# Kernel optimization log

Measured on AMD Instinct MI355X. Metric: run time of the kernel, lower is better.

## Reference

```python
"""One layer of a hybrid autoregressive decoder trunk with parallel head groups (Hymba-style).

The mixing width (= D_MODEL) is split into two head groups that read the same RMS-normalised input
through ONE combined input projection and write through ONE output projection:
  * group A: HGRN2 gated linear recurrence with state expansion (16 heads, key/forget dim 128, value dim 128),
    evaluated in chunkwise form, with a learned layer-indexed forget-gate lower bound and a swish output gate;
  * group B: chunked causal gMLP spatial gating (16 channel groups of 128), u * (W_s norm(v) + b) with a
    lower-triangular 128x128 position-mixing matrix per group inside chunks of 128 positions.
Sandwich RMSNorm around both sub-layers, dense SwiGLU channel mixer, and a sigmoid-gated per-layer input
embedding added after the channel mixer.

Inputs:  x (BATCH, SEQ, D_MODEL) float32, p (DEPTH, BATCH, SEQ, 256) float32, plus per-layer weights.
Output:  (BATCH, SEQ, D_MODEL).
"""
import jax, jax.numpy as jnp
from jax import lax

D_MODEL = 4096
BATCH = 4
SEQ = 4096
DEPTH = 1

MIX_WIDTH = D_MODEL
HEAD_DIM = 128
A_WIDTH = MIX_WIDTH // 2
A_HEADS = A_WIDTH // HEAD_DIM
A_KEY_DIM = 128
A_KEY_WIDTH = A_HEADS * A_KEY_DIM
B_WIDTH = MIX_WIDTH - A_WIDTH
B_GROUP_DIM = 128
B_GROUPS = B_WIDTH // B_GROUP_DIM
GMLP_CHUNK = 128
GLA_CHUNK = 64
IN_COLS = 2 * A_KEY_WIDTH + 2 * A_WIDTH + 2 * B_WIDTH
D_FF = ((8 * D_MODEL + 3 * 256 - 1) // (3 * 256)) * 256
PLE_DIM = 256
EPS = 1e-6


def _rmsnorm(x, w):
    xf = x.astype(jnp.float32)
    y = xf * lax.rsqrt(jnp.mean(xf * xf, axis=-1, keepdims=True) + EPS)
    return (y * w.astype(jnp.float32)).astype(x.dtype)


def _hgrn2(q, f_pre, i_in, g, lb, norm_w):
    bsz, t, _ = q.shape
    n = t // GLA_CHUNK
    f32 = jnp.float32
    lbf = lb.astype(f32)
    qf = jax.nn.silu(q.astype(f32))
    f = lbf + (1.0 - lbf) * jax.nn.sigmoid(f_pre.astype(f32))
    kf = 1.0 - f
    logf = jnp.log(jnp.maximum(f, 1e-30))

    def to_chunks(a, d):
        return a.reshape(bsz, n, GLA_CHUNK, A_HEADS, d).transpose(1, 0, 3, 2, 4)

    qc = to_chunks(qf, A_KEY_DIM)
    kc = to_chunks(kf, A_KEY_DIM)
    vc = to_chunks(i_in.astype(f32), HEAD_DIM)
    bc = jnp.cumsum(to_chunks(logf, A_KEY_DIM), axis=3)
    causal = jnp.tril(jnp.ones((GLA_CHUNK, GLA_CHUNK), dtype=bool))[:, :, None]

    def step(state, inp):
        q_c, k_c, v_c, b_c = inp
        inter = jnp.einsum('bhtk,bhkv->bhtv', q_c * jnp.exp(b_c), state)
        diff = b_c[:, :, :, None, :] - b_c[:, :, None, :, :]
        decay = jnp.exp(jnp.where(causal, diff, -jnp.inf))
        scores = jnp.einsum('bhtk,bhsk,bhtsk->bhts', q_c, k_c, decay)
        intra = jnp.einsum('bhts,bhsv->bhtv', scores, v_c)
        b_end = b_c[:, :, -1:, :]
        new_state = (jnp.exp(b_end[:, :, 0, :])[..., None] * state
                     + jnp.einsum('bhsk,bhsv->bhkv', k_c * jnp.exp(b_end - b_c), v_c))
        return new_state, inter + intra

    s0 = jnp.zeros((bsz, A_HEADS, A_KEY_DIM, HEAD_DIM), f32)
    _, o = lax.scan(step, s0, (qc, kc, vc, bc))
    o = o.transpose(1, 0, 3, 2, 4).reshape(bsz, t, A_HEADS, HEAD_DIM)
    o = o * lax.rsqrt(jnp.mean(o * o, axis=-1, keepdims=True) + EPS)
    o = o.reshape(bsz, t, A_WIDTH) * norm_w.astype(f32) * jax.nn.silu(g.astype(f32))
    return o.astype(q.dtype)


def _gmlp(u, v, ln_w, ln_b, w_s, b_s):
    bsz, t, _ = u.shape
    n = t // GMLP_CHUNK
    f32 = jnp.float32
    uf = jax.nn.gelu(u.astype(f32), approximate=False)
    vf = jax.nn.gelu(v.astype(f32), approximate=False)
    mu = jnp.mean(vf, axis=-1, keepdims=True)
    var = jnp.mean(jnp.square(vf - mu), axis=-1, keepdims=True)
    vf = (vf - mu) * lax.rsqrt(var + EPS) * ln_w.astype(f32) + ln_b.astype(f32)
    vc = vf.reshape(bsz, n, GMLP_CHUNK, B_GROUPS, B_GROUP_DIM)
    tril = jnp.tril(jnp.ones((GMLP_CHUNK, GMLP_CHUNK), f32))
    w = w_s.astype(f32) * tril
    z = jnp.einsum('gts,bnsgd->bntgd', w, vc) + b_s.astype(f32).T[None, None, :, :, None]
    return (uf * z.reshape(bsz, t, B_WIDTH)).astype(u.dtype)


def setup_inputs(seed: int = 0) -> dict:
    key = jax.random.key(seed)
    ks = jax.random.split(key, 20)
    nrm = jax.random.normal
    f32 = jnp.float32

    def gain(k, shape):
        return 1.0 + 0.01 * nrm(k, shape, f32)

    return {
        "x": nrm(ks[0], (BATCH, SEQ, D_MODEL), f32),
        "p": nrm(ks[1], (DEPTH, BATCH, SEQ, PLE_DIM), f32),
        "pre_mix_w": gain(ks[2], (DEPTH, D_MODEL)),
        "w_in": nrm(ks[3], (DEPTH, D_MODEL, IN_COLS), f32) * D_MODEL ** -0.5,
        "lb_param": nrm(ks[4], (DEPTH + 1, A_KEY_WIDTH), f32) * 0.5,
        "a_norm_w": gain(ks[5], (DEPTH, A_WIDTH)),
        "gmlp_ln_w": gain(ks[6], (DEPTH, B_WIDTH)),
        "gmlp_ln_b": 0.01 * nrm(ks[7], (DEPTH, B_WIDTH), f32),
        "w_spatial": nrm(ks[8], (DEPTH, B_GROUPS, GMLP_CHUNK, GMLP_CHUNK), f32) * GMLP_CHUNK ** -0.5,
        "b_spatial": gain(ks[9], (DEPTH, B_GROUPS, GMLP_CHUNK)),
        "w_out": nrm(ks[10], (DEPTH, MIX_WIDTH, D_MODEL), f32) * MIX_WIDTH ** -0.5,
        "post_mix_w": gain(ks[11], (DEPTH, D_MODEL)),
        "pre_ffn_w": gain(ks[12], (DEPTH, D_MODEL)),
        "w_gate": nrm(ks[13], (DEPTH, D_MODEL, D_FF), f32) * D_MODEL ** -0.5,
        "w_up": nrm(ks[14], (DEPTH, D_MODEL, D_FF), f32) * D_MODEL ** -0.5,
        "w_down": nrm(ks[15], (DEPTH, D_FF, D_MODEL), f32) * D_FF ** -0.5,
        "post_ffn_w": gain(ks[16], (DEPTH, D_MODEL)),
        "w_ple": nrm(ks[17], (DEPTH, PLE_DIM, D_MODEL), f32) * PLE_DIM ** -0.5,
        "w_ple_gate": nrm(ks[18], (DEPTH, D_MODEL, D_MODEL), f32) * D_MODEL ** -0.5,
        "post_ple_w": gain(ks[19], (DEPTH, D_MODEL)),
    }


def reference(x, p, pre_mix_w, w_in, lb_param, a_norm_w, gmlp_ln_w, gmlp_ln_b, w_spatial, b_spatial,
              w_out, post_mix_w, pre_ffn_w, w_gate, w_up, w_down, post_ffn_w, w_ple, w_ple_gate, post_ple_w):
    lower_bounds = jnp.cumsum(jax.nn.softmax(lb_param.astype(jnp.float32), axis=0), axis=0)
    splits = [A_KEY_WIDTH,
              2 * A_KEY_WIDTH,
              2 * A_KEY_WIDTH + A_WIDTH,
              2 * A_KEY_WIDTH + 2 * A_WIDTH,
              2 * A_KEY_WIDTH + 2 * A_WIDTH + B_WIDTH]
    for l in range(DEPTH):
        h = _rmsnorm(x, pre_mix_w[l])
        proj = h @ w_in[l]
        q, f_pre, i_in, g, u, v = jnp.split(proj, splits, axis=-1)
        a_out = _hgrn2(q, f_pre, i_in, g, lower_bounds[l], a_norm_w[l])
        b_out = _gmlp(u, v, gmlp_ln_w[l], gmlp_ln_b[l], w_spatial[l], b_spatial[l])
        mix = jnp.concatenate([a_out, b_out], axis=-1) @ w_out[l]
        x = x + _rmsnorm(mix, post_mix_w[l])
        h = _rmsnorm(x, pre_ffn_w[l])
        ff = (jax.nn.silu(h @ w_gate[l]) * (h @ w_up[l])) @ w_down[l]
        x = x + _rmsnorm(ff, post_ffn_w[l])
        gate = jax.nn.sigmoid(x @ w_ple_gate[l])
        x = x + _rmsnorm((p[l] @ w_ple[l]) * gate, post_ple_w[l])
    return x
```

## Files before the change

### kernel.hip

```cpp
#include <hip/hip_runtime.h>
#include <cstdio>
#include <cstdint>
namespace pg8 {
#define PG8_LAS __attribute__((address_space(3)))
typedef unsigned short bf16_t;
typedef short bf16x8 __attribute__((ext_vector_type(8)));
typedef float f32x4 __attribute__((ext_vector_type(4)));
typedef unsigned u32x4 __attribute__((ext_vector_type(4)));
constexpr int BM = 256, BK = 64, HALF = 128, HTB = HALF * BK * 2  , STAGE_BYTES = 8 * HTB, NXCD = 8, WGM = 8;

__host__ __device__ __forceinline__ int lds_byte(int r, int c) { const int st = (r >> 4) * 2 + (c >> 5), rr = r & 15, cc = c & 31, ob = rr * 64 + cc * 2; return st * 1024 + (ob ^ (((ob >> 9) & 1) << 5)); }
__host__ __device__ __forceinline__ void stage_rc(int b, int& R, int& C) { const int st = b / 1024, sb = b % 1024, swz = sb ^ (((sb >> 9) & 1) << 5); R = (st >> 1) * 16 + swz / 64; C = (st & 1) * 32 + (swz % 64) / 2; }
__host__ __device__ __forceinline__ int perm32(int rho) { const int n = rho >> 4, i = rho & 15; return 8 * (i >> 2) + 4 * n + (i & 3); }

struct Unit { int pm, pn; };
struct Gemm { const bf16_t* A; const bf16_t* Bt; int M, N, K; };

struct StaticOrder {
    int nM, nN, nwg, G, c;
    __host__ __device__ void init(int M, int N, int G_, int c_) { nM = M / BM; nN = N / BM; nwg = nM * nN; G = G_; c = c_; }
    __host__ __device__ bool next(int i, Unit& u) const {
        const long L = (long)i * G + c; if (L >= nwg) return false;
        int wgid = (int)L; { const int q = nwg / NXCD, r = nwg % NXCD, xcd = wgid % NXCD, off = wgid / NXCD; wgid = (xcd < r ? xcd * (q + 1) : r * (q + 1) + (xcd - r) * q) + off; }
        const int nig = WGM * nN, gid = wgid / nig, fm = gid * WGM, gsz = (nM - fm) < WGM ? (nM - fm) : WGM;
        u.pm = fm + ((wgid % nig) % gsz); u.pn = (wgid % nig) / gsz; return true;
    }
    __device__ __forceinline__ void a_ready(const Unit&) const {}
    __device__ __forceinline__ void done(const Unit&) const {}
};

__device__ __forceinline__ unsigned cvt_pk_bf16(float lo, float hi) { unsigned r; asm volatile("v_cvt_pk_bf16_f32 %0, %1, %2" : "=v"(r) : "v"(lo), "v"(hi)); return r; }
typedef float f32x2 __attribute__((ext_vector_type(2)));
__device__ __forceinline__ f32x2 gelu_pk(f32x2 v) {
    const f32x2 av = __builtin_elementwise_abs(v), d = av * 0.2316418882f + 1.0f;
    f32x2 t; t.x = __builtin_amdgcn_rcpf(d.x); t.y = __builtin_amdgcn_rcpf(d.y);
    f32x2 q = t * 0.5307027145f + (-0.7265760135f); q = q * t + 0.7107068705f; q = q * t + (-0.142248368f); q = q * t + 0.127414796f; q = q * t;
    const f32x2 s = (v * v) * (-0.72134752044f);
    f32x2 e; e.x = __builtin_amdgcn_exp2f(s.x); e.y = __builtin_amdgcn_exp2f(s.y);
    const f32x2 m = v * (q * e), r = v - m;
    f32x2 o; o.x = v.x < 0.f ? m.x : r.x; o.y = v.y < 0.f ? m.y : r.y; return o;
}

template <int ACT  > struct EpiBf16 {
    static constexpr bool PERM = true, AFTER_DRAIN = false; static_assert(ACT == 0 || ACT == 1, "EpiBf16: ACT is 0 (none) or 1 (gelu_pk)");
    bf16_t* O; int ldc; const float* bias; int split_cols; size_t split_stride; float scale0;
    __device__ __forceinline__ void operator()(const f32x4 (&acc)[2][2][4][2], const Unit& u, int wr, int wc, int fr, int fq) const {
        const int row0 = u.pm * BM + wr * 64 + fr; int colt = u.pn * BM; bf16_t* base = O;
        float sc = 1.f; if (split_cols) { const int t = colt / split_cols; base += (size_t)t * split_stride; colt -= t * split_cols; if (t == 0) sc = scale0; }
        const int col0 = colt + wc * 32 + 8 * fq, bcol0 = u.pn * BM + wc * 32 + 8 * fq;
        f32x4 bv[2][2];
#pragma unroll
        for (int bj = 0; bj < 2; ++bj)
#pragma unroll
            for (int n = 0; n < 2; ++n) bv[bj][n] = bias ? *(const f32x4*)(bias + bcol0 + bj * HALF + 4 * n) : (f32x4){0.f, 0.f, 0.f, 0.f};
#pragma unroll
        for (int ai = 0; ai < 2; ++ai)
#pragma unroll
            for (int m = 0; m < 4; ++m) { bf16_t* rowp = base + (size_t)(row0 + ai * HALF + m * 16) * ldc + col0;
#pragma unroll
                for (int bj = 0; bj < 2; ++bj) { f32x4 v0 = acc[ai][bj][m][0] + bv[bj][0], v1 = acc[ai][bj][m][1] + bv[bj][1];
                    if (ACT == 1) { f32x2 a = gelu_pk((f32x2){v0[0], v0[1]}), b = gelu_pk((f32x2){v0[2], v0[3]}), c = gelu_pk((f32x2){v1[0], v1[1]}), d = gelu_pk((f32x2){v1[2], v1[3]});
                        v0 = (f32x4){a.x, a.y, b.x, b.y}; v1 = (f32x4){c.x, c.y, d.x, d.y}; }
                    v0 = v0 * sc; v1 = v1 * sc; u32x4 w; w.x = cvt_pk_bf16(v0[0], v0[1]); w.y = cvt_pk_bf16(v0[2], v0[3]); w.z = cvt_pk_bf16(v1[0], v1[1]); w.w = cvt_pk_bf16(v1[2], v1[3]);
                    *(u32x4*)(rowp + bj * HALF) = w; } }
    }
};
__device__ __forceinline__ float fast_sigmoid(float x) { return __builtin_amdgcn_rcpf(1.0f + __builtin_amdgcn_exp2f(-1.44269504089f * x)); }
struct EpiSwiGLU {
    static constexpr bool PERM = true, AFTER_DRAIN = false;
    bf16_t* O; int ldc;
    __device__ __forceinline__ void operator()(const f32x4 (&acc)[2][2][4][2], const Unit& u, int wr, int wc, int fr, int fq) const {
        const int row0 = u.pm * BM + wr * 64 + fr, col0 = u.pn * HALF + wc * 32 + 8 * fq;
#pragma unroll
        for (int ai = 0; ai < 2; ++ai)
#pragma unroll
            for (int m = 0; m < 4; ++m) { bf16_t* rowp = O + (size_t)(row0 + ai * HALF + m * 16) * ldc + col0;
                float h[8];
#pragma unroll
                for (int n = 0; n < 2; ++n)
#pragma unroll
                    for (int j = 0; j < 4; ++j) { const float g = acc[ai][0][m][n][j], up = acc[ai][1][m][n][j]; h[4 * n + j] = g * fast_sigmoid(g) * up; }
                u32x4 w; w.x = cvt_pk_bf16(h[0], h[1]); w.y = cvt_pk_bf16(h[2], h[3]); w.z = cvt_pk_bf16(h[4], h[5]); w.w = cvt_pk_bf16(h[6], h[7]);
                *(u32x4*)rowp = w; }
    }
};
struct EpiPleGate {
    static constexpr bool PERM = true, AFTER_DRAIN = false;
    bf16_t* T; int ldc;
    __device__ __forceinline__ void operator()(const f32x4 (&acc)[2][2][4][2], const Unit& u, int wr, int wc, int fr, int fq) const {
        const int row0 = u.pm * BM + wr * 64 + fr, col0 = u.pn * BM + wc * 32 + 8 * fq;
#pragma unroll
        for (int ai = 0; ai < 2; ++ai)
#pragma unroll
            for (int m = 0; m < 4; ++m) { bf16_t* rowp = T + (size_t)(row0 + ai * HALF + m * 16) * ldc + col0;
#pragma unroll
                for (int bj = 0; bj < 2; ++bj) { const u32x4 pw = *(const u32x4*)(rowp + bj * HALF);
                    float o[8];
#pragma unroll
                    for (int n = 0; n < 2; ++n)
#pragma unroll
                        for (int j = 0; j < 4; ++j) { const unsigned word = pw[2 * n + (j >> 1)]; const float pv = __uint_as_float((j & 1) ? (word & 0xffff0000u) : (word << 16));
                            o[4 * n + j] = pv * fast_sigmoid(acc[ai][bj][m][n][j]); }
                    u32x4 w; w.x = cvt_pk_bf16(o[0], o[1]); w.y = cvt_pk_bf16(o[2], o[3]); w.z = cvt_pk_bf16(o[4], o[5]); w.w = cvt_pk_bf16(o[6], o[7]);
                    *(u32x4*)(rowp + bj * HALF) = w; } }
    }
};
template <class Epi, class Sched, bool ALIGN_EPI = false, bool SP2 = false>
__device__ __forceinline__ void gemm_phase(PG8_LAS unsigned char* lds, const Gemm g, const Sched& S, const Epi& E) {
    int tid_o = threadIdx.x; asm volatile("" : "+v"(tid_o));
    const int tid = tid_o, wid = __builtin_amdgcn_readfirstlane(tid >> 6), lane = tid & 63, wr = wid >> 2, wc = wid & 3, fr = lane & 15, fq = lane >> 4;
    const int K = g.K, nt = K / BK;
    unsigned voffA[2], voffB[2];
#pragma unroll
    for (int i = 0; i < 2; ++i) { int R, C; stage_rc(tid * 16 + i * 8192, R, C); const int Rb = Epi::PERM ? ((R & ~31) + perm32(R & 31)) : R;
        voffA[i] = (unsigned)(R * K + C) * 2u; voffB[i] = (unsigned)(Rb * K + C) * 2u; }
    const size_t kstep = (size_t)(BK * 2);
    const size_t hstep = (size_t)HALF * K * 2;
    const size_t tstep = 2 * hstep;
    const unsigned ldsw = (unsigned)wid * 1024u;
    const int aoff = lds_byte(wr * 64 + fr, fq * 8), boff = lds_byte(wc * 32 + fr, fq * 8);
#define PG8_SA(b, h) (((b) * 2 + (h)) * HTB)
#define PG8_SB(b, h) ((4 + (b) * 2 + (h)) * HTB)
#define PG8_STAGE(bufoff, gbase, voff) do { _Pragma("unroll") for (int _i = 0; _i < 2; ++_i) \
        __builtin_amdgcn_global_load_lds((const unsigned*)((const char*)(gbase) + (voff)[_i]), (PG8_LAS unsigned*)(lds + (bufoff) + ldsw + _i * 8192), 16, 0, 0); } while (0)
#define PG8_LDA(dst, b, h) do { _Pragma("unroll") for (int m = 0; m < 4; ++m) _Pragma("unroll") for (int k = 0; k < 2; ++k) dst[m][k] = *(const PG8_LAS bf16x8*)(lds + PG8_SA(b, h) + aoff + m * 2048 + k * 1024); } while (0)
#define PG8_LDB(dst, b, h) do { _Pragma("unroll") for (int n = 0; n < 2; ++n) _Pragma("unroll") for (int k = 0; k < 2; ++k) dst[n][k] = *(const PG8_LAS bf16x8*)(lds + PG8_SB(b, h) + boff + n * 2048 + k * 1024); } while (0)
#define PG8_MMA(ai, bj, At, Bt) do { __builtin_amdgcn_s_setprio(1); _Pragma("unroll") for (int m = 0; m < 4; ++m) _Pragma("unroll") for (int n = 0; n < 2; ++n) _Pragma("unroll") for (int k = 0; k < 2; ++k) \
        acc[ai][bj][m][n] = __builtin_amdgcn_mfma_f32_16x16x32_bf16(Bt[n][k], At[m][k], acc[ai][bj][m][n], 0, 0, 0); __builtin_amdgcn_s_setprio(0); } while (0)
#define PG8_WAIT_V(n) asm volatile("s_waitcnt vmcnt(" #n ")" ::: "memory")
#define PG8_WAIT_L(n) asm volatile("s_waitcnt lgkmcnt(" #n ")" ::: "memory")
#define PG8_BAR __builtin_amdgcn_s_barrier()
#define PG8_SCHED __builtin_amdgcn_sched_barrier(0)
    Unit cur, nxt; int ui = 0;
    if (!S.next(0, cur)) return;
    f32x4 acc[2][2][4][2];
#pragma unroll
    for (int a = 0; a < 2; ++a)
#pragma unroll
        for (int b = 0; b < 2; ++b)
#pragma unroll
            for (int m = 0; m < 4; ++m)
#pragma unroll
                for (int n = 0; n < 2; ++n) acc[a][b][m][n] = (f32x4){0.f, 0.f, 0.f, 0.f};
    bf16x8 At[4][2], B0[2][2], B1[2][2];
    const char* cA = (const char*)g.A + (size_t)cur.pm * tstep; const char* cB = (const char*)g.Bt + (size_t)cur.pn * tstep;
    S.a_ready(cur);
    if constexpr (SP2) {
        PG8_STAGE(PG8_SB(0, 0), cB, voffB); PG8_STAGE(PG8_SB(0, 1), cB + hstep, voffB); PG8_STAGE(PG8_SA(0, 0), cA, voffA); PG8_STAGE(PG8_SA(0, 1), cA + hstep, voffA);
        if (wr == 1) PG8_BAR;
        PG8_WAIT_V(2); PG8_BAR;
        PG8_STAGE(PG8_SB(1, 0), cB + kstep, voffB); PG8_STAGE(PG8_SA(1, 0), cA + kstep, voffA); PG8_STAGE(PG8_SB(1, 1), cB + hstep + kstep, voffB);
        PG8_WAIT_V(6); PG8_BAR;
    } else {
        PG8_STAGE(PG8_SB(0, 0), cB, voffB); PG8_STAGE(PG8_SA(0, 0), cA, voffA); PG8_STAGE(PG8_SB(0, 1), cB + hstep, voffB); PG8_STAGE(PG8_SA(0, 1), cA + hstep, voffA);
        if (wr == 1) PG8_BAR;
        PG8_WAIT_V(4); PG8_BAR;
        PG8_STAGE(PG8_SB(1, 0), cB + kstep, voffB); PG8_STAGE(PG8_SA(1, 0), cA + kstep, voffA); PG8_STAGE(PG8_SB(1, 1), cB + hstep + kstep, voffB);
        PG8_WAIT_V(6); PG8_BAR;
    }
    for (;;) {
        const bool has_next = S.next(ui + 1, nxt);
        const char* nA = has_next ? (const char*)g.A + (size_t)nxt.pm * tstep : cA; const char* nB = has_next ? (const char*)g.Bt + (size_t)nxt.pn * tstep : cB;
        for (int t = 0; t < nt; t += 2) {
            const bool last = (t == nt - 2);
            const char* a1 = cA + (size_t)(t + 1) * kstep;
            const char* a2 = last ? nA : cA + (size_t)(t + 2) * kstep; const char* b2 = last ? nB : cB + (size_t)(t + 2) * kstep;
            const char* a3 = a2 + kstep; const char* b3 = b2 + kstep;
            if (last && has_next) S.a_ready(nxt);
            if constexpr (SP2) {
            PG8_LDB(B0, 0, 0); PG8_LDB(B1, 0, 1); PG8_SCHED; PG8_LDA(At, 0, 0); PG8_STAGE(PG8_SA(1, 1), a1 + hstep, voffA);
            PG8_WAIT_V(8); PG8_WAIT_L(0); PG8_BAR; PG8_MMA(0, 0, At, B0); PG8_MMA(0, 1, At, B1); PG8_BAR; PG8_SCHED;
            PG8_LDA(At, 0, 1); PG8_STAGE(PG8_SB(0, 0), b2, voffB); PG8_STAGE(PG8_SB(0, 1), b2 + hstep, voffB); PG8_STAGE(PG8_SA(0, 0), a2, voffA);
            PG8_WAIT_V(8); PG8_WAIT_L(0); PG8_BAR; PG8_MMA(1, 0, At, B0); PG8_MMA(1, 1, At, B1); PG8_BAR; PG8_SCHED;
            PG8_LDB(B0, 1, 0); PG8_LDB(B1, 1, 1); PG8_SCHED; PG8_LDA(At, 1, 0); PG8_STAGE(PG8_SA(0, 1), a2 + hstep, voffA);
            PG8_WAIT_V(8); PG8_WAIT_L(0); PG8_BAR; PG8_MMA(0, 0, At, B0); PG8_MMA(0, 1, At, B1); PG8_BAR; PG8_SCHED;
            PG8_LDA(At, 1, 1); PG8_STAGE(PG8_SB(1, 0), b3, voffB); PG8_STAGE(PG8_SB(1, 1), b3 + hstep, voffB); PG8_STAGE(PG8_SA(1, 0), a3, voffA);
            PG8_WAIT_V(8); PG8_WAIT_L(0); PG8_BAR; PG8_MMA(1, 0, At, B0); PG8_MMA(1, 1, At, B1); PG8_BAR; PG8_SCHED;
            } else {
            PG8_LDB(B0, 0, 0); PG8_SCHED; PG8_LDA(At, 0, 0); PG8_STAGE(PG8_SA(1, 1), a1 + hstep, voffA);
            PG8_WAIT_L(8); PG8_BAR; PG8_WAIT_L(0); PG8_MMA(0, 0, At, B0); PG8_BAR; PG8_SCHED;
            PG8_LDB(B1, 0, 1); PG8_STAGE(PG8_SB(0, 0), b2, voffB);
            PG8_BAR; PG8_WAIT_L(0); PG8_MMA(0, 1, At, B1); PG8_BAR;
            PG8_LDA(At, 0, 1); PG8_STAGE(PG8_SA(0, 0), a2, voffA);
            PG8_BAR; PG8_WAIT_L(0); PG8_MMA(1, 0, At, B0); PG8_BAR; PG8_SCHED;
            PG8_STAGE(PG8_SB(0, 1), b2 + hstep, voffB);
            PG8_WAIT_V(6); PG8_BAR; PG8_MMA(1, 1, At, B1); PG8_BAR;
            PG8_LDB(B0, 1, 0); PG8_SCHED; PG8_LDA(At, 1, 0); PG8_STAGE(PG8_SA(0, 1), a2 + hstep, voffA);
            PG8_WAIT_L(8); PG8_BAR; PG8_WAIT_L(0); PG8_MMA(0, 0, At, B0); PG8_BAR; PG8_SCHED;
            PG8_LDB(B1, 1, 1); PG8_STAGE(PG8_SB(1, 0), b3, voffB);
            PG8_BAR; PG8_WAIT_L(0); PG8_MMA(0, 1, At, B1); PG8_BAR;
            PG8_LDA(At, 1, 1); PG8_STAGE(PG8_SA(1, 0), a3, voffA);
            PG8_BAR; PG8_WAIT_L(0); PG8_MMA(1, 0, At, B0); PG8_BAR; PG8_SCHED;
            PG8_STAGE(PG8_SB(1, 1), b3 + hstep, voffB);
            PG8_WAIT_V(6); PG8_BAR; PG8_MMA(1, 1, At, B1); PG8_BAR;
            }
        }
        if constexpr (ALIGN_EPI) { if (wr == 0) PG8_BAR; }
        if constexpr (!Epi::AFTER_DRAIN) { E(acc, cur, wr, wc, fr, fq); S.done(cur); }
        if (!has_next) break;
#pragma unroll
        for (int a = 0; a < 2; ++a)
#pragma unroll
            for (int b = 0; b < 2; ++b)
#pragma unroll
                for (int m = 0; m < 4; ++m)
#pragma unroll
                    for (int n = 0; n < 2; ++n) acc[a][b][m][n] = (f32x4){0.f, 0.f, 0.f, 0.f};
        cur = nxt; cA = nA; cB = nB; ++ui;
        if constexpr (ALIGN_EPI) { if (wr == 1) PG8_BAR; }
    }
    PG8_WAIT_V(0);
    if constexpr (!ALIGN_EPI) { if (wr == 0) PG8_BAR; }
    PG8_BAR;
    if constexpr (Epi::AFTER_DRAIN) { E.fused(acc, cur, wr, wc, fr, fq, lds, wid, lane); S.done(cur); }
#undef PG8_SA
#undef PG8_SB
#undef PG8_STAGE
#undef PG8_LDA
#undef PG8_LDB
#undef PG8_MMA
#undef PG8_WAIT_V
#undef PG8_WAIT_L
#undef PG8_BAR
#undef PG8_SCHED
}
}
constexpr int NWAVES = 8;
constexpr int BATCH = 4, T = 4096, D = 4096, M = BATCH * T;
constexpr int NIN = 12288, AW = 2048, FF = 11008, NGU = 2 * FF, PLE = 256, NHEAD = 16, HD = 128;
constexpr int C_Q = 0, C_F = 2048, C_I = 4096, C_G = 6144, C_U = 8192, C_V = 10240;
constexpr float EPS = 1e-6f;

constexpr size_t MiB = 1u << 20;
constexpr size_t WS_CTL = 0, CTL_ZERO_BYTES = 1 * MiB;
constexpr size_t WS_LB = 1 * MiB;
constexpr size_t WS_WIN = 2 * MiB;
constexpr size_t WS_WOUT = 98 * MiB;
constexpr size_t WS_WGU = 130 * MiB;
constexpr size_t WS_WDN = 302 * MiB;
constexpr size_t WS_WPG = 388 * MiB;
constexpr size_t WS_WPLE = 420 * MiB;
constexpr size_t WS_H = 422 * MiB;
constexpr size_t WS_PROJ = 550 * MiB;
constexpr size_t WS_PB = 934 * MiB;
constexpr size_t WS_END = 942 * MiB;
constexpr size_t WS_FF = 2 * MiB;
constexpr int CW_BAR = 4096;

constexpr int RING_BYTES = 131072, LDSCTL_OFF = RING_BYTES, MISC_OFF = LDSCTL_OFF + 320, LDS_BYTES = 147456;

#define GAS __attribute__((address_space(1)))
#define LAS __attribute__((address_space(3)))
typedef unsigned short bf16;
typedef unsigned v4u __attribute__((ext_vector_type(4)));
typedef unsigned v2u __attribute__((ext_vector_type(2)));
typedef float f32x4 __attribute__((ext_vector_type(4)));
typedef float f32x16 __attribute__((ext_vector_type(16)));
typedef short bf16x8 __attribute__((ext_vector_type(8)));
typedef GAS unsigned gu32;
#define LDS_WAIT() asm volatile("s_waitcnt lgkmcnt(0)" ::: "memory")
#define VM_WAIT() asm volatile("s_waitcnt vmcnt(0)" ::: "memory")
__device__ __forceinline__ unsigned f2bf(float f) { unsigned u = __builtin_bit_cast(unsigned, f); return (u + 0x7fffu + ((u >> 16) & 1u)) >> 16; }
__device__ __forceinline__ unsigned pk2(float lo, float hi) { return f2bf(lo) | (f2bf(hi) << 16); }
__device__ __forceinline__ float bf_lo(unsigned w) { return __uint_as_float(w << 16); }
__device__ __forceinline__ float bf_hi(unsigned w) { return __uint_as_float(w & 0xffff0000u); }
__device__ __forceinline__ float bf2f(bf16 b) { return __uint_as_float(((unsigned)b) << 16); }
__device__ __forceinline__ float sigmoidf_(float x) { return 1.0f / (1.0f + __expf(-x)); }
__device__ __forceinline__ float gelu1(float v) {
    const float av = fabsf(v), t = __builtin_amdgcn_rcpf(av * 0.2316418882f + 1.0f);
    float q = t * 0.5307027145f + (-0.7265760135f); q = q * t + 0.7107068705f; q = q * t + (-0.142248368f); q = q * t + 0.127414796f; q = q * t;
    const float e = __builtin_amdgcn_exp2f((v * v) * (-0.72134752044f));
    const float m = v * (q * e);
    return v < 0.f ? m : v - m;
}
__device__ __forceinline__ float wave_sum(float v) {
#pragma unroll
    for (int o = 1; o < 64; o <<= 1) v += __shfl_xor(v, o);
    return v;
}
#define XB_TMO      128
#define XB_XCNT(j)  (256  + 64 * (j))
#define XB_XSUB(j)  (1280 + 64 * (j))
#define XB_XGEN(j)  (2304 + 64 * (j))
#define XB_TOP      3328
#define XB_TOPGEN   3392
#define XCD_BAR_WORDS 3456
#define XB_SPIN_CAP (1u << 18)

__device__ __forceinline__ unsigned xb_ld(unsigned* p)              { return __hip_atomic_load(p, __ATOMIC_RELAXED, __HIP_MEMORY_SCOPE_AGENT); }
__device__ __forceinline__ unsigned xb_add(unsigned* p, unsigned v) { return __hip_atomic_fetch_add(p, v, __ATOMIC_RELAXED, __HIP_MEMORY_SCOPE_AGENT); }
__device__ __forceinline__ unsigned xb_xcc_id() { return (unsigned)__builtin_amdgcn_s_getreg((3 << 11) | 20) & 0xFu; }
#define XB_SPIN(cond, bar) do { unsigned _sp = 0; while (cond) { __builtin_amdgcn_s_sleep(1); \
    if ((++_sp & 255u) == 0u) { if (xb_ld(&(bar)[XB_TMO])) break; if (_sp > XB_SPIN_CAP) { atomicAdd(&(bar)[XB_TMO], 1u); break; } } } } while (0)

struct XcdBarrier {
    unsigned* bar; unsigned x;
    volatile LAS unsigned* st;
};

__device__ __forceinline__ XcdBarrier xcd_barrier_post(unsigned* bar, volatile LAS unsigned* st) {
    XcdBarrier b; b.bar = bar; b.x = xb_xcc_id(); b.st = st;
    if (threadIdx.x == 0) (void)xb_add(&bar[XB_XCNT(b.x)], 1u);
    return b;
}
__device__ __forceinline__ void xcd_barrier_complete(unsigned* bar, unsigned x, unsigned& nloc, unsigned& nx) {
    const unsigned G = gridDim.x * gridDim.y * gridDim.z;
    unsigned sum, cnt, mine, sp = 0u;
    for (;;) {
        sum = 0u; cnt = 0u; mine = 0u;
#pragma unroll
        for (unsigned j = 0; j < 16; ++j) { const unsigned c = xb_ld(&bar[XB_XCNT(j)]); sum += c; cnt += (c > 0u) ? 1u : 0u; mine = (j == x) ? c : mine; }
        if (sum == G) break;
        __builtin_amdgcn_s_sleep(1);
        if ((++sp & 255u) == 0u) { if (xb_ld(&bar[XB_TMO])) break; if (sp > XB_SPIN_CAP) { atomicAdd(&bar[XB_TMO], 1u); break; } }
    }
    nloc = mine > 0u ? mine : 1u; nx = cnt > 0u ? cnt : 1u;
}

__device__ __forceinline__ void xcd_barrier(const XcdBarrier& b) {
    asm volatile("s_waitcnt vmcnt(0)" ::: "memory");
    __syncthreads();
    if (threadIdx.x == 0) {
        unsigned* bar = b.bar;
        __builtin_amdgcn_s_waitcnt(0);
        unsigned nloc = b.st[0], nx = b.st[1];
        if (nloc == 0u) { xcd_barrier_complete(bar, b.x, nloc, nx); b.st[0] = nloc; b.st[1] = nx; }
        const unsigned old = xb_add(&bar[XB_XSUB(b.x)], 1u);
        const unsigned gen = old / nloc;
        if (old + 1u == (gen + 1u) * nloc) {
            __builtin_amdgcn_fence(__ATOMIC_RELEASE, "agent");
            asm volatile("s_waitcnt vmcnt(0)" ::: "memory");
            const unsigned og = xb_add(&bar[XB_TOP], 1u);
            const unsigned tg = og / nx;
            if (og + 1u == (tg + 1u) * nx) xb_add(&bar[XB_TOPGEN], 1u);
            else XB_SPIN(xb_ld(&bar[XB_TOPGEN]) == tg, bar);
            __builtin_amdgcn_fence(__ATOMIC_ACQUIRE, "agent");
            xb_add(&bar[XB_XGEN(b.x)], 1u);
            asm volatile("s_waitcnt vmcnt(0)" ::: "memory");
        } else {
            XB_SPIN(xb_ld(&bar[XB_XGEN(b.x)]) == gen, bar);
            __builtin_amdgcn_fence(__ATOMIC_ACQUIRE, "agent");
            asm volatile("s_waitcnt vmcnt(0)" ::: "memory");
        }
    }
    __syncthreads();
}
__device__ __forceinline__ void p0_transpose_item(const float* W, int K, int N, bf16* WT, int k0, int n0, int drow0, LAS float* scr, int lane) {
    float v[32];
#pragma unroll
    for (int i = 0; i < 32; ++i) { const int kk = 2 * i + (lane >> 5); v[i] = W[(size_t)(k0 + kk) * N + n0 + (lane & 31)]; }
#pragma unroll
    for (int i = 0; i < 32; ++i) { const int kk = 2 * i + (lane >> 5); scr[kk * 33 + (lane & 31)] = v[i]; }
    LDS_WAIT(); asm volatile("" ::: "memory");
    const int c = lane & 7;
#pragma unroll
    for (int j = 0; j < 4; ++j) { const int n = (lane >> 3) + 8 * j; const LAS float* s = scr + (8 * c) * 33 + n;
        v4u o; o.x = pk2(s[0 * 33], s[1 * 33]); o.y = pk2(s[2 * 33], s[3 * 33]); o.z = pk2(s[4 * 33], s[5 * 33]); o.w = pk2(s[6 * 33], s[7 * 33]);
        *(GAS v4u*)(WT + (size_t)(drow0 + n) * K + k0 + 8 * c) = o; }
    LDS_WAIT(); asm volatile("" ::: "memory");
}
__device__ __forceinline__ void load_row_f32(const float* row, int lane, f32x4 (&v)[16]) {
    const GAS f32x4* p = (const GAS f32x4*)row + lane;
#pragma unroll
    for (int j = 0; j < 16; ++j) v[j] = p[64 * j];
}
__device__ __forceinline__ void load_row_bf16(const bf16* row, int lane, f32x4 (&v)[16]) {
    const GAS v2u* p = (const GAS v2u*)row + lane;
#pragma unroll
    for (int j = 0; j < 16; ++j) { const v2u w = p[64 * j]; v[j] = (f32x4){bf_lo(w.x), bf_hi(w.x), bf_lo(w.y), bf_hi(w.y)}; }
}
__device__ __forceinline__ float row_sumsq(const f32x4 (&v)[16]) {
    float s = 0.f;
#pragma unroll
    for (int j = 0; j < 16; ++j) s += (v[j].x * v[j].x + v[j].y * v[j].y) + (v[j].z * v[j].z + v[j].w * v[j].w);
    return wave_sum(s);
}
__device__ __forceinline__ void store_row_bf16(bf16* row, int lane, const f32x4 (&v)[16]) {
    GAS v2u* p = (GAS v2u*)row + lane;
#pragma unroll
    for (int j = 0; j < 16; ++j) { v2u w; w.x = pk2(v[j].x, v[j].y); w.y = pk2(v[j].z, v[j].w); p[64 * j] = w; }
}
__device__ __forceinline__ void store_row_f32(float* row, int lane, const f32x4 (&v)[16]) {
    GAS f32x4* p = (GAS f32x4*)row + lane;
#pragma unroll
    for (int j = 0; j < 16; ++j) p[64 * j] = v[j];
}
template <int MODE> __device__ __forceinline__ void row_pass(const bf16* Ab, const float* Xin, float* Xout, bf16* Hb, const float* w1, const float* w2, int gw, int ngw, int lane) {
    for (int m = gw; m < M; m += ngw) {
        asm volatile("" ::: "memory");
        v2u ap[16]; f32x4 x[16];
        { const GAS v2u* p = (const GAS v2u*)(Ab + (size_t)m * D) + lane;
#pragma unroll
          for (int j = 0; j < 16; ++j) ap[j] = p[64 * j]; }
        load_row_f32(Xin + (size_t)m * D, lane, x);
        float s = 0.f;
#pragma unroll
        for (int j = 0; j < 16; ++j) { const float a0 = bf_lo(ap[j].x), a1 = bf_hi(ap[j].x), a2 = bf_lo(ap[j].y), a3 = bf_hi(ap[j].y); s += (a0 * a0 + a1 * a1) + (a2 * a2 + a3 * a3); }
        const float r1 = rsqrtf(wave_sum(s) * (1.0f / D) + EPS);
        asm volatile("" ::: "memory");
        const GAS f32x4* wp1 = (const GAS f32x4*)w1 + lane;
#pragma unroll
        for (int j = 0; j < 16; ++j) { const f32x4 w = wp1[64 * j]; const f32x4 a = (f32x4){bf_lo(ap[j].x), bf_hi(ap[j].x), bf_lo(ap[j].y), bf_hi(ap[j].y)}; x[j] = x[j] + a * r1 * w; }
        store_row_f32(Xout + (size_t)m * D, lane, x);
        if (MODE == 0) {
            const float r2 = rsqrtf(row_sumsq(x) * (1.0f / D) + EPS);
            asm volatile("" ::: "memory");
            const GAS f32x4* wp2 = (const GAS f32x4*)w2 + lane;
#pragma unroll
            for (int j = 0; j < 16; ++j) x[j] = x[j] * r2 * wp2[64 * j];
            store_row_bf16(Hb + (size_t)m * D, lane, x);
        } else if (MODE == 1) {
            store_row_bf16(Hb + (size_t)m * D, lane, x);
        }
    }
}

#define MFMA32(a, b, c) __builtin_amdgcn_mfma_f32_32x32x16_bf16((a), (b), (c), 0, 0, 0)
__device__ __forceinline__ int crow(int reg, int h) { return (reg & 3) + 8 * (reg >> 2) + 4 * h; }
constexpr int QH_OFF = 0, KH_OFF = 17408, KHT_OFF = 34816, VT_OFF = 53248, AM_OFF = 71680, ST_OFF = 80896, SEG_OFF = 115712, OL_OFF = 0;
constexpr int LDQ = 272  , LDT = 144  , LDO = 528  ;
static_assert(SEG_OFF + 2048 <= RING_BYTES && 64 * LDO <= KHT_OFF, "hgrn2 LDS map");

__device__ __forceinline__ void hgrn2_unit(LAS unsigned char* L, const bf16* proj, const float* lbv, const float* anw, bf16* mixin, int b, int h, int tid) {
    const int lane = tid & 63, wave = __builtin_amdgcn_readfirstlane(tid >> 6), r32 = lane & 31, hh = lane >> 5;
    const int k = tid & 127, seg = tid >> 7;
    const float lb = lbv[HD * h + k], oml = 1.0f - lb;
    for (int e = tid; e < 1024; e += 512) { const int t = e >> 5, s = 32 + (e & 31); *(LAS bf16*)(L + AM_OFF + t * LDT + s * 2) = (bf16)0; }
    f32x16 S0, S1;
#pragma unroll
    for (int i = 0; i < 16; ++i) { S0[i] = 0.f; S1[i] = 0.f; }
    const int svi = wave >> 1, ski = 2 * (wave & 1);
    const int oti = wave >> 2, ovi = wave & 3;
    const LAS float* sg = (const LAS float*)(L + SEG_OFF);
    for (int n = 0; n < T / 64; ++n) {
        const size_t row0 = (size_t)b * T + 64 * n;
        const bf16* pr = proj + (row0 + 16 * seg) * NIN + HD * h + k;
        float qv[16], bl[16], kf[16]; unsigned iv[16];
#pragma unroll
        for (int i = 0; i < 16; ++i) { qv[i] = bf2f(pr[(size_t)i * NIN + C_Q]); bl[i] = bf2f(pr[(size_t)i * NIN + C_F]); iv[i] = pr[(size_t)i * NIN + C_I]; }
        float cum = 0.f;
#pragma unroll
        for (int i = 0; i < 16; ++i) { const float f = lb + oml * sigmoidf_(bl[i]); cum += __logf(fmaxf(f, 1e-30f)); bl[i] = cum; kf[i] = 1.0f - f; qv[i] = qv[i] * sigmoidf_(qv[i]); }
        *(LAS float*)(L + SEG_OFF + (seg * 128 + k) * 4) = cum;
        { v4u w0, w1; w0.x = iv[0] | (iv[1] << 16); w0.y = iv[2] | (iv[3] << 16); w0.z = iv[4] | (iv[5] << 16); w0.w = iv[6] | (iv[7] << 16);
          w1.x = iv[8] | (iv[9] << 16); w1.y = iv[10] | (iv[11] << 16); w1.z = iv[12] | (iv[13] << 16); w1.w = iv[14] | (iv[15] << 16);
          LAS v4u* vt = (LAS v4u*)(L + VT_OFF + k * LDT + 32 * seg); vt[0] = w0; vt[1] = w1; }
        __syncthreads();
        {
            const float t0 = sg[k], t1 = sg[128 + k], t2 = sg[256 + k];
            const float off = (seg > 0 ? t0 : 0.f) + (seg > 1 ? t1 : 0.f) + (seg > 2 ? t2 : 0.f);
            const float r = t0 + t1;
            unsigned kt[16];
#pragma unroll
            for (int i = 0; i < 16; ++i) { const float bt = off + bl[i];
                const float qh = qv[i] * __expf(fminf(bt - r, 80.f)), kh = kf[i] * __expf(fminf(r - bt, 80.f));
                const unsigned kb = f2bf(kh); kt[i] = kb;
                *(LAS bf16*)(L + QH_OFF + (16 * seg + i) * LDQ + k * 2) = (bf16)f2bf(qh);
                *(LAS bf16*)(L + KH_OFF + (16 * seg + i) * LDQ + k * 2) = (bf16)kb; }
            v4u w0, w1; w0.x = kt[0] | (kt[1] << 16); w0.y = kt[2] | (kt[3] << 16); w0.z = kt[4] | (kt[5] << 16); w0.w = kt[6] | (kt[7] << 16);
            w1.x = kt[8] | (kt[9] << 16); w1.y = kt[10] | (kt[11] << 16); w1.z = kt[12] | (kt[13] << 16); w1.w = kt[14] | (kt[15] << 16);
            LAS v4u* kp = (LAS v4u*)(L + KHT_OFF + k * LDT + 32 * seg); kp[0] = w0; kp[1] = w1;
        }
        const int kk0 = 32 * ski + r32, kk1 = kk0 + 32;
        const float er0 = __expf(sg[kk0] + sg[128 + kk0]), er1 = __expf(sg[kk1] + sg[128 + kk1]);
        const float ee0 = __expf(sg[256 + kk0] + sg[384 + kk0]), ee1 = __expf(sg[256 + kk1] + sg[384 + kk1]);
#pragma unroll
        for (int i = 0; i < 16; ++i) { S0[i] *= er0; S1[i] *= er1; const int v = 32 * svi + crow(i, hh);
            *(LAS bf16*)(L + ST_OFF + v * LDQ + kk0 * 2) = (bf16)f2bf(S0[i]); *(LAS bf16*)(L + ST_OFF + v * LDQ + kk1 * 2) = (bf16)f2bf(S1[i]); }
        __syncthreads();
        f32x16 O;
#pragma unroll
        for (int i = 0; i < 16; ++i) O[i] = 0.f;
#pragma unroll
        for (int ks = 0; ks < 8; ++ks) { const bf16x8 a = *(const LAS bf16x8*)(L + QH_OFF + (32 * oti + r32) * LDQ + 32 * ks + 16 * hh);
            const bf16x8 bb = *(const LAS bf16x8*)(L + ST_OFF + (32 * ovi + r32) * LDQ + 32 * ks + 16 * hh); O = MFMA32(a, bb, O); }
#pragma unroll
        for (int ss = 0; ss < 4; ++ss) { const bf16x8 a = *(const LAS bf16x8*)(L + VT_OFF + (32 * svi + r32) * LDT + 32 * ss + 16 * hh);
            const bf16x8 b0 = *(const LAS bf16x8*)(L + KHT_OFF + (32 * ski + r32) * LDT + 32 * ss + 16 * hh);
            const bf16x8 b1 = *(const LAS bf16x8*)(L + KHT_OFF + (32 * ski + 32 + r32) * LDT + 32 * ss + 16 * hh);
            S0 = MFMA32(a, b0, S0); S1 = MFMA32(a, b1, S1); }
#pragma unroll
        for (int i = 0; i < 16; ++i) { S0[i] *= ee0; S1[i] *= ee1; }
        if (wave < 3) {
            const int ti = wave ? 1 : 0, si = (wave == 2) ? 1 : 0;
            f32x16 Sc;
#pragma unroll
            for (int i = 0; i < 16; ++i) Sc[i] = 0.f;
#pragma unroll
            for (int ks = 0; ks < 8; ++ks) { const bf16x8 a = *(const LAS bf16x8*)(L + QH_OFF + (32 * ti + r32) * LDQ + 32 * ks + 16 * hh);
                const bf16x8 bb = *(const LAS bf16x8*)(L + KH_OFF + (32 * si + r32) * LDQ + 32 * ks + 16 * hh); Sc = MFMA32(a, bb, Sc); }
#pragma unroll
            for (int i = 0; i < 16; ++i) { const int t = 32 * ti + crow(i, hh), s = 32 * si + r32; const float val = (s <= t) ? Sc[i] : 0.f;
                *(LAS bf16*)(L + AM_OFF + t * LDT + s * 2) = (bf16)f2bf(val); }
        }
        __syncthreads();
#pragma unroll
        for (int ss = 0; ss < 4; ++ss) { const bf16x8 a = *(const LAS bf16x8*)(L + AM_OFF + (32 * oti + r32) * LDT + 32 * ss + 16 * hh);
            const bf16x8 bb = *(const LAS bf16x8*)(L + VT_OFF + (32 * ovi + r32) * LDT + 32 * ss + 16 * hh); O = MFMA32(a, bb, O); }
#pragma unroll
        for (int i = 0; i < 16; ++i) { const int t = 32 * oti + crow(i, hh), v = 32 * ovi + r32; *(LAS float*)(L + OL_OFF + t * LDO + v * 4) = O[i]; }
        __syncthreads();
        {
            const int t = tid >> 3, c = tid & 7;
            const LAS f32x4* op = (const LAS f32x4*)(L + OL_OFF + t * LDO + c * 64);
            f32x4 o4[4]; float ssq = 0.f;
#pragma unroll
            for (int q = 0; q < 4; ++q) { o4[q] = op[q]; ssq += (o4[q].x * o4[q].x + o4[q].y * o4[q].y) + (o4[q].z * o4[q].z + o4[q].w * o4[q].w); }
            ssq += __shfl_xor(ssq, 1); ssq += __shfl_xor(ssq, 2); ssq += __shfl_xor(ssq, 4);
            const float rstd = rsqrtf(ssq * (1.0f / HD) + EPS);
            const GAS v4u* gp = (const GAS v4u*)(proj + (row0 + t) * NIN + C_G + HD * h + 16 * c);
            const GAS f32x4* wp = (const GAS f32x4*)(anw + HD * h + 16 * c);
            GAS v4u* dst = (GAS v4u*)(mixin + (row0 + t) * D + HD * h + 16 * c);
#pragma unroll
            for (int half = 0; half < 2; ++half) { const v4u g = gp[half]; const f32x4 wa = wp[2 * half], wb = wp[2 * half + 1]; const f32x4 oa = o4[2 * half], ob = o4[2 * half + 1];
                float gv[8] = {bf_lo(g.x), bf_hi(g.x), bf_lo(g.y), bf_hi(g.y), bf_lo(g.z), bf_hi(g.z), bf_lo(g.w), bf_hi(g.w)};
                float ov[8] = {oa.x * wa.x, oa.y * wa.y, oa.z * wa.z, oa.w * wa.w, ob.x * wb.x, ob.y * wb.y, ob.z * wb.z, ob.w * wb.w};
#pragma unroll
                for (int j = 0; j < 8; ++j) ov[j] = ov[j] * rstd * gv[j] * sigmoidf_(gv[j]);
                v4u w; w.x = pk2(ov[0], ov[1]); w.y = pk2(ov[2], ov[3]); w.z = pk2(ov[4], ov[5]); w.w = pk2(ov[6], ov[7]); dst[half] = w; }
        }
        __syncthreads();
    }
}

constexpr int GA_OFF = 0, GV_OFF = 34816, GS_OFF = 69632;
__device__ __forceinline__ void gmlp_unit(LAS unsigned char* L, const bf16* proj, const float* lnw, const float* lnb, const float* wsp, const float* bsp, bf16* mixin, int b, int n, int tid) {
    const int lane = tid & 63, wave = __builtin_amdgcn_readfirstlane(tid >> 6), r32 = lane & 31, hh = lane >> 5;
    const size_t row0 = (size_t)b * T + 128 * n;
    LAS float* stat = (LAS float*)(L + GS_OFF);
    for (int rr = 0; rr < 16; ++rr) { const int row = 16 * wave + rr;
        const GAS v4u* vp = (const GAS v4u*)(proj + (row0 + row) * NIN + C_V) + lane;
        float x[32]; float s = 0.f;
#pragma unroll
        for (int j = 0; j < 4; ++j) { const v4u w = vp[64 * j];
            x[8 * j + 0] = gelu1(bf_lo(w.x)); x[8 * j + 1] = gelu1(bf_hi(w.x)); x[8 * j + 2] = gelu1(bf_lo(w.y)); x[8 * j + 3] = gelu1(bf_hi(w.y));
            x[8 * j + 4] = gelu1(bf_lo(w.z)); x[8 * j + 5] = gelu1(bf_hi(w.z)); x[8 * j + 6] = gelu1(bf_lo(w.w)); x[8 * j + 7] = gelu1(bf_hi(w.w)); }
#pragma unroll
        for (int j = 0; j < 32; ++j) s += x[j];
        const float mean = wave_sum(s) * (1.0f / AW); float d2 = 0.f;
#pragma unroll
        for (int j = 0; j < 32; ++j) { const float d = x[j] - mean; d2 += d * d; }
        const float rstd = rsqrtf(wave_sum(d2) * (1.0f / AW) + EPS);
        if (lane == 0) { stat[2 * row] = mean; stat[2 * row + 1] = rstd; } }
    __syncthreads();
    const int ti = wave >> 1, di0 = 2 * (wave & 1);
    for (int g = 0; g < 16; ++g) {
        {
            const int t = tid >> 2, sq = tid & 3;
            const GAS f32x4* wp = (const GAS f32x4*)(wsp + ((size_t)g * 128 + t) * 128 + 32 * sq);
            LAS v4u* dst = (LAS v4u*)(L + GA_OFF + t * LDQ + 64 * sq);
#pragma unroll
            for (int q2 = 0; q2 < 4; ++q2) { const f32x4 a = wp[2 * q2], c = wp[2 * q2 + 1]; const int s0 = 32 * sq + 8 * q2;
                v4u w; w.x = pk2(s0 + 0 <= t ? a.x : 0.f, s0 + 1 <= t ? a.y : 0.f); w.y = pk2(s0 + 2 <= t ? a.z : 0.f, s0 + 3 <= t ? a.w : 0.f);
                w.z = pk2(s0 + 4 <= t ? c.x : 0.f, s0 + 5 <= t ? c.y : 0.f); w.w = pk2(s0 + 6 <= t ? c.z : 0.f, s0 + 7 <= t ? c.w : 0.f); dst[q2] = w; }
        }
        {
            const int d = tid & 127, seg = tid >> 7, c = 128 * g + d; const float lw = lnw[c], lbb = lnb[c];
            const bf16* vp = proj + (row0 + 32 * seg) * NIN + C_V + c;
            unsigned y[32];
#pragma unroll
            for (int i = 0; i < 32; ++i) { const float raw = bf2f(vp[(size_t)i * NIN]); const int s = 32 * seg + i;
                y[i] = f2bf((gelu1(raw) - stat[2 * s]) * stat[2 * s + 1] * lw + lbb); }
            LAS v4u* dst = (LAS v4u*)(L + GV_OFF + d * LDQ + 64 * seg);
#pragma unroll
            for (int q = 0; q < 4; ++q) { v4u w; w.x = y[8 * q] | (y[8 * q + 1] << 16); w.y = y[8 * q + 2] | (y[8 * q + 3] << 16); w.z = y[8 * q + 4] | (y[8 * q + 5] << 16); w.w = y[8 * q + 6] | (y[8 * q + 7] << 16); dst[q] = w; }
        }
        __syncthreads();
        f32x16 Z0, Z1;
#pragma unroll
        for (int i = 0; i < 16; ++i) { Z0[i] = 0.f; Z1[i] = 0.f; }
        for (int ss = 0; ss < 2 * ti + 2; ++ss) { const bf16x8 a = *(const LAS bf16x8*)(L + GA_OFF + (32 * ti + r32) * LDQ + 32 * ss + 16 * hh);
            const bf16x8 b0 = *(const LAS bf16x8*)(L + GV_OFF + (32 * di0 + r32) * LDQ + 32 * ss + 16 * hh);
            const bf16x8 b1 = *(const LAS bf16x8*)(L + GV_OFF + (32 * di0 + 32 + r32) * LDQ + 32 * ss + 16 * hh);
            Z0 = MFMA32(a, b0, Z0); Z1 = MFMA32(a, b1, Z1); }
#pragma unroll
        for (int i = 0; i < 16; ++i) { const int t = 32 * ti + crow(i, hh); const float bs = bsp[g * 128 + t];
            const bf16* up = proj + (row0 + t) * NIN + C_U + 128 * g + 32 * di0 + r32; bf16* op = mixin + (row0 + t) * D + AW + 128 * g + 32 * di0 + r32;
            op[0] = (bf16)f2bf(gelu1(bf2f(up[0])) * (Z0[i] + bs)); op[32] = (bf16)f2bf(gelu1(bf2f(up[32])) * (Z1[i] + bs)); }
        __syncthreads();
    }
}
struct Args { const float* in[20]; float* out; unsigned char* ws; };
__global__ void __launch_bounds__(NWAVES * 64, 2) hymba_fwd(Args args) {
    extern __shared__ __attribute__((aligned(16))) unsigned char lds[];
    LAS unsigned char* L = (LAS unsigned char*)lds;
    volatile LAS unsigned* MISC = (volatile LAS unsigned*)(L + MISC_OFF);
#define FRESH_IDS() int tid = threadIdx.x; asm volatile("" : "+v"(tid)); const int lane = tid & 63, wave = __builtin_amdgcn_readfirstlane(tid >> 6), gw = blockIdx.x * NWAVES + wave; (void)lane; (void)gw
    const int G = gridDim.x, NGW = G * NWAVES;
    unsigned char* ws = args.ws;
    gu32* ctl = (gu32*)(ws + WS_CTL);
    const float* x = args.in[0]; const float* p = args.in[1]; const float* pre_mix_w = args.in[2]; const float* w_in = args.in[3]; const float* lb_param = args.in[4];
    const float* a_norm_w = args.in[5]; const float* ln_w = args.in[6]; const float* ln_b = args.in[7]; const float* w_sp = args.in[8]; const float* b_sp = args.in[9];
    const float* w_out = args.in[10]; const float* post_mix_w = args.in[11]; const float* pre_ffn_w = args.in[12]; const float* w_gate = args.in[13]; const float* w_up = args.in[14];
    const float* w_down = args.in[15]; const float* post_ffn_w = args.in[16]; const float* w_ple = args.in[17]; const float* w_pg = args.in[18]; const float* post_ple_w = args.in[19];
    float* out = args.out;
    float* lbv = (float*)(ws + WS_LB);
    bf16* Win_t = (bf16*)(ws + WS_WIN); bf16* Wout_t = (bf16*)(ws + WS_WOUT); bf16* Wgu_t = (bf16*)(ws + WS_WGU); bf16* Wdn_t = (bf16*)(ws + WS_WDN);
    bf16* Wpg_t = (bf16*)(ws + WS_WPG); bf16* Wple_t = (bf16*)(ws + WS_WPLE);
    bf16* HB = (bf16*)(ws + WS_H); bf16* PROJ = (bf16*)(ws + WS_PROJ); bf16* PB = (bf16*)(ws + WS_PB); bf16* FFB = (bf16*)(ws + WS_FF);

    for (int u = threadIdx.x; u < (LDS_BYTES - LDSCTL_OFF) / 4; u += NWAVES * 64) ((LAS unsigned*)(L + LDSCTL_OFF))[u] = 0u;
    __syncthreads();
    XcdBarrier bar = xcd_barrier_post((unsigned*)(ctl + CW_BAR), MISC + 8);

    {
        FRESH_IDS();
        LAS float* scr = (LAS float*)(L + wave * 16384);
        constexpr int I_IN = (D / 64) * (NIN / 32), I_OUT = (D / 64) * (D / 32), I_G = (D / 64) * (FF / 32), I_DN = (FF / 64) * (D / 32), I_PG = I_OUT, I_PLE = (PLE / 64) * (D / 32);
        constexpr int NITEMS = I_IN + I_OUT + 2 * I_G + I_DN + I_PG + I_PLE;
        for (int it = gw; it < NITEMS; it += NGW) {
            int r = it;
            if (r < I_IN) { const int nb = NIN / 32; p0_transpose_item(w_in, D, NIN, Win_t, 64 * (r / nb), 32 * (r % nb), 32 * (r % nb), scr, lane); continue; } r -= I_IN;
            if (r < I_OUT) { const int nb = D / 32; p0_transpose_item(w_out, D, D, Wout_t, 64 * (r / nb), 32 * (r % nb), 32 * (r % nb), scr, lane); continue; } r -= I_OUT;
            if (r < I_G) { const int nb = FF / 32, n0 = 32 * (r % nb); p0_transpose_item(w_gate, D, FF, Wgu_t, 64 * (r / nb), n0, 256 * (n0 >> 7) + (n0 & 127), scr, lane); continue; } r -= I_G;
            if (r < I_G) { const int nb = FF / 32, n0 = 32 * (r % nb); p0_transpose_item(w_up, D, FF, Wgu_t, 64 * (r / nb), n0, 256 * (n0 >> 7) + 128 + (n0 & 127), scr, lane); continue; } r -= I_G;
            if (r < I_DN) { const int nb = D / 32; p0_transpose_item(w_down, FF, D, Wdn_t, 64 * (r / nb), 32 * (r % nb), 32 * (r % nb), scr, lane); continue; } r -= I_DN;
            if (r < I_PG) { const int nb = D / 32; p0_transpose_item(w_pg, D, D, Wpg_t, 64 * (r / nb), 32 * (r % nb), 32 * (r % nb), scr, lane); continue; } r -= I_PG;
            { const int nb = D / 32; p0_transpose_item(w_ple, PLE, D, Wple_t, 64 * (r / nb), 32 * (r % nb), 32 * (r % nb), scr, lane); }
        }
        for (int m = gw; m < M; m += NGW) {
            asm volatile("" ::: "memory");
            f32x4 v[16]; load_row_f32(x + (size_t)m * D, lane, v);
            const float r = rsqrtf(row_sumsq(v) * (1.0f / D) + EPS);
            const GAS f32x4* wp = (const GAS f32x4*)pre_mix_w + lane;
#pragma unroll
            for (int j = 0; j < 16; ++j) v[j] = v[j] * r * wp[64 * j];
            store_row_bf16(HB + (size_t)m * D, lane, v);
        }
        for (int m = gw; m < M; m += NGW) {
            const f32x4 v = ((const GAS f32x4*)(p + (size_t)m * PLE))[lane]; v2u w; w.x = pk2(v.x, v.y); w.y = pk2(v.z, v.w); ((GAS v2u*)(PB + (size_t)m * PLE))[lane] = w;
        }
        if (blockIdx.x == 0) for (int k = tid; k < AW; k += NWAVES * 64) lbv[k] = 1.0f / (1.0f + __expf(lb_param[AW + k] - lb_param[k]));
    }
    xcd_barrier(bar);

    {
        pg8::Gemm g{HB, Win_t, M, NIN, D}; pg8::StaticOrder S; S.init(M, NIN, G, (int)blockIdx.x);
        pg8::EpiBf16<0> E{PROJ, NIN, nullptr, 0, 0, 1.f};
        pg8::gemm_phase<pg8::EpiBf16<0>, pg8::StaticOrder, true, true>(L, g, S, E);
    }
    xcd_barrier(bar);

    for (int u = blockIdx.x; u < 192; u += G) {
        FRESH_IDS();
        if (u < 64) hgrn2_unit(L, PROJ, lbv, a_norm_w, HB, u >> 4, u & 15, tid);
        else gmlp_unit(L, PROJ, ln_w, ln_b, w_sp, b_sp, HB, (u - 64) >> 5, (u - 64) & 31, tid);
    }
    xcd_barrier(bar);

    {
        pg8::Gemm g{HB, Wout_t, M, D, D}; pg8::StaticOrder S; S.init(M, D, G, (int)blockIdx.x);
        pg8::EpiBf16<0> E{PROJ, D, nullptr, 0, 0, 1.f};
        pg8::gemm_phase<pg8::EpiBf16<0>, pg8::StaticOrder, true, true>(L, g, S, E);
    }
    xcd_barrier(bar);
    { FRESH_IDS(); row_pass<0>(PROJ, x, out, HB, post_mix_w, pre_ffn_w, gw, NGW, lane); }
    xcd_barrier(bar);

    {
        pg8::Gemm g{HB, Wgu_t, M, NGU, D}; pg8::StaticOrder S; S.init(M, NGU, G, (int)blockIdx.x);
        pg8::EpiSwiGLU E{PROJ, FF};
        pg8::gemm_phase<pg8::EpiSwiGLU, pg8::StaticOrder, true, true>(L, g, S, E);
    }
    xcd_barrier(bar);

    {
        pg8::Gemm g{PROJ, Wdn_t, M, D, FF}; pg8::StaticOrder S; S.init(M, D, G, (int)blockIdx.x);
        pg8::EpiBf16<0> E{FFB, D, nullptr, 0, 0, 1.f};
        pg8::gemm_phase<pg8::EpiBf16<0>, pg8::StaticOrder, true, true>(L, g, S, E);
    }
    xcd_barrier(bar);
    { FRESH_IDS(); row_pass<1>(FFB, out, out, HB, post_ffn_w, nullptr, gw, NGW, lane); }
    xcd_barrier(bar);

    {
        pg8::Gemm g{PB, Wple_t, M, D, PLE}; pg8::StaticOrder S; S.init(M, D, G, (int)blockIdx.x);
        pg8::EpiBf16<0> E{PROJ, D, nullptr, 0, 0, 1.f};
        pg8::gemm_phase<pg8::EpiBf16<0>, pg8::StaticOrder, true, true>(L, g, S, E);
    }
    VM_WAIT(); __syncthreads();
    {
        pg8::Gemm g{HB, Wpg_t, M, D, D}; pg8::StaticOrder S; S.init(M, D, G, (int)blockIdx.x);
        pg8::EpiPleGate E{PROJ, D};
        pg8::gemm_phase<pg8::EpiPleGate, pg8::StaticOrder, true, true>(L, g, S, E);
    }
    xcd_barrier(bar);
    { FRESH_IDS(); row_pass<2>(PROJ, out, out, nullptr, post_ple_w, nullptr, gw, NGW, lane); }
}

extern "C" void kernel_launch(void* const* d_in, const int* in_sizes, int n_in, void* d_out, int out_size, void* d_ws, size_t ws_size, hipStream_t stream) {
    static int grid = 0;
    if (grid == 0) {
        if (n_in != 20 || in_sizes[0] != M * D || out_size != M * D || ws_size < WS_END) { fprintf(stderr, "kernel_launch: unexpected shapes (n_in %d, in0 %d, out %d, ws %zu); nothing launched\n", n_in, n_in > 0 ? in_sizes[0] : -1, out_size, ws_size); grid = -1; return; }
        int dev = 0, cus = 0, per_cu = 0;
        if (hipGetDevice(&dev) != hipSuccess || hipDeviceGetAttribute(&cus, hipDeviceAttributeMultiprocessorCount, dev) != hipSuccess) { grid = -1; return; }
        if (hipFuncSetAttribute((const void*)hymba_fwd, hipFuncAttributeMaxDynamicSharedMemorySize, LDS_BYTES) != hipSuccess) { fprintf(stderr, "kernel_launch: hipFuncSetAttribute failed\n"); grid = -1; return; }
        if (hipOccupancyMaxActiveBlocksPerMultiprocessor(&per_cu, (const void*)hymba_fwd, NWAVES * 64, LDS_BYTES) != hipSuccess || per_cu < 1) { fprintf(stderr, "kernel_launch: occupancy query reports %d blocks per CU\n", per_cu); }
        (void)hipGetLastError();
        grid = cus;
    }
    if (grid < 0) return;
    if (hipMemsetAsync((char*)d_ws + WS_CTL, 0, CTL_ZERO_BYTES, stream) != hipSuccess) return;
    Args a{};
    for (int i = 0; i < 20; ++i) a.in[i] = (const float*)d_in[i];
    a.out = (float*)d_out; a.ws = (unsigned char*)d_ws;
    hipLaunchKernelGGL(hymba_fwd, dim3(grid), dim3(NWAVES * 64), LDS_BYTES, stream, a);
}
```

Measured before the change: 6.832 ms.

## Fuse gate/cumsum prep into projection epilogue and overlap weight transposes with recurrence

Moves HGRN2 forget-gate sigmoid/log/chunk cumsum, q swish and swish-gate norm weights into the input-projection GEMM epilogue, and computes gMLP LayerNorm statistics via atomics there. The HGRN2 recurrence is pinned to 64 workgroups, while the remaining workgroups run finer-grained gMLP units, the PLE GEMM and the FFN/gate weight transposes concurrently. The pre-FFN RMSNorm scale is folded into the weights and a per-row scale applied in the SwiGLU epilogue. The residual stream is kept in bf16 scratch, and the output buffer is reused as scratch. This trades simpler phases for more complex epilogues and heterogeneous work split, and requires at least 128 CUs.

```diff
diff --git a/kernel.hip b/kernel.hip
--- a/kernel.hip
+++ b/kernel.hip
@@ -68,33 +68,33 @@
 __device__ __forceinline__ float fast_sigmoid(float x) { return __builtin_amdgcn_rcpf(1.0f + __builtin_amdgcn_exp2f(-1.44269504089f * x)); }
 struct EpiSwiGLU {
     static constexpr bool PERM = true, AFTER_DRAIN = false;
-    bf16_t* O; int ldc;
+    bf16_t* O; int ldc; const float* rs;
     __device__ __forceinline__ void operator()(const f32x4 (&acc)[2][2][4][2], const Unit& u, int wr, int wc, int fr, int fq) const {
         const int row0 = u.pm * BM + wr * 64 + fr, col0 = u.pn * HALF + wc * 32 + 8 * fq;
 #pragma unroll
         for (int ai = 0; ai < 2; ++ai)
 #pragma unroll
-            for (int m = 0; m < 4; ++m) { bf16_t* rowp = O + (size_t)(row0 + ai * HALF + m * 16) * ldc + col0;
+            for (int m = 0; m < 4; ++m) { bf16_t* rowp = O + (size_t)(row0 + ai * HALF + m * 16) * ldc + col0; const float rr = rs[row0 + ai * HALF + m * 16];
                 float h[8];
 #pragma unroll
                 for (int n = 0; n < 2; ++n)
 #pragma unroll
-                    for (int j = 0; j < 4; ++j) { const float g = acc[ai][0][m][n][j], up = acc[ai][1][m][n][j]; h[4 * n + j] = g * fast_sigmoid(g) * up; }
+                    for (int j = 0; j < 4; ++j) { const float g = acc[ai][0][m][n][j] * rr, up = acc[ai][1][m][n][j] * rr; h[4 * n + j] = g * fast_sigmoid(g) * up; }
                 u32x4 w; w.x = cvt_pk_bf16(h[0], h[1]); w.y = cvt_pk_bf16(h[2], h[3]); w.z = cvt_pk_bf16(h[4], h[5]); w.w = cvt_pk_bf16(h[6], h[7]);
                 *(u32x4*)rowp = w; }
     }
 };
 struct EpiPleGate {
     static constexpr bool PERM = true, AFTER_DRAIN = false;
-    bf16_t* T; int ldc;
+    const bf16_t* P; bf16_t* T; int ldc;
     __device__ __forceinline__ void operator()(const f32x4 (&acc)[2][2][4][2], const Unit& u, int wr, int wc, int fr, int fq) const {
         const int row0 = u.pm * BM + wr * 64 + fr, col0 = u.pn * BM + wc * 32 + 8 * fq;
 #pragma unroll
         for (int ai = 0; ai < 2; ++ai)
 #pragma unroll
-            for (int m = 0; m < 4; ++m) { bf16_t* rowp = T + (size_t)(row0 + ai * HALF + m * 16) * ldc + col0;
-#pragma unroll
-                for (int bj = 0; bj < 2; ++bj) { const u32x4 pw = *(const u32x4*)(rowp + bj * HALF);
+            for (int m = 0; m < 4; ++m) { bf16_t* rowp = T + (size_t)(row0 + ai * HALF + m * 16) * ldc + col0; const bf16_t* srcp = P + (size_t)(row0 + ai * HALF + m * 16) * ldc + col0;
+#pragma unroll
+                for (int bj = 0; bj < 2; ++bj) { const u32x4 pw = *(const u32x4*)(srcp + bj * HALF);
                     float o[8];
 #pragma unroll
                     for (int n = 0; n < 2; ++n)
@@ -103,6 +103,90 @@
                             o[4 * n + j] = pv * fast_sigmoid(acc[ai][bj][m][n][j]); }
                     u32x4 w; w.x = cvt_pk_bf16(o[0], o[1]); w.y = cvt_pk_bf16(o[2], o[3]); w.z = cvt_pk_bf16(o[4], o[5]); w.w = cvt_pk_bf16(o[6], o[7]);
                     *(u32x4*)(rowp + bj * HALF) = w; } }
+    }
+};
+template <int CTRL> __device__ __forceinline__ float dpp_row_shr(float x) { return __builtin_bit_cast(float, __builtin_amdgcn_update_dpp(0, __builtin_bit_cast(int, x), CTRL, 0xf, 0xf, true)); }
+__device__ __forceinline__ float fast_exp(float x) { return __builtin_amdgcn_exp2f(1.44269504089f * x); }
+struct EpiProj {
+    static constexpr bool PERM = true, AFTER_DRAIN = false;
+    bf16_t* O; int ldc; float* vstat; const float* lbv; const float* anw; float* RE;
+    __device__ __forceinline__ void operator()(f32x4 (&acc)[2][2][4][2], const Unit& u, int wr_, int wc_, int fr_, int fq_) const {
+        int tz = threadIdx.x; asm volatile("" : "+v"(tz)); const int wr = tz >> 8, wc = (tz >> 6) & 3, fr = tz & 15, fq = (tz >> 4) & 3; (void)wr_; (void)wc_; (void)fr_; (void)fq_;
+        const int row0 = u.pm * BM + wr * 64 + fr;
+        if (u.pn < 16) {
+            const int cq = 128 * u.pn + wc * 32 + 8 * fq;
+            const int lane = 16 * fq + fr; const int bsrc = ((lane & 48) | 15) << 2;
+#pragma clang loop unroll(disable)
+            for (int c = 0; c < 8; ++c) {
+                const float lb = lbv[cq + c], oml = 1.0f - lb;
+#pragma unroll
+                for (int ai = 0; ai < 2; ++ai) {
+                    float bsc[4], kf[4], tot[4];
+#pragma unroll
+                    for (int m = 0; m < 4; ++m) { const float f = lb + oml * fast_sigmoid(acc[ai][1][m][0][0]); kf[m] = 1.0f - f;
+                        float x = __builtin_amdgcn_logf(fmaxf(f, 1e-30f)) * 0.69314718056f;
+                        x += dpp_row_shr<0x111>(x); x += dpp_row_shr<0x112>(x); x += dpp_row_shr<0x114>(x); x += dpp_row_shr<0x118>(x);
+                        bsc[m] = x; tot[m] = __builtin_bit_cast(float, __builtin_amdgcn_ds_bpermute(bsrc, __builtin_bit_cast(int, x))); }
+                    const float r = tot[0] + tot[1];
+                    bsc[1] += tot[0]; bsc[2] += r; bsc[3] += r + tot[2];
+                    if (fr == 0) { const int chunk = u.pm * 4 + ai * 2 + wr; float* rp = RE + (size_t)chunk * 2048 + cq + c; rp[0] = r; rp[(size_t)(16384 / 64) * 2048] = tot[2] + tot[3]; }
+#pragma unroll
+                    for (int m = 0; m < 4; ++m) { const float q = acc[ai][0][m][0][0], d = bsc[m] - r;
+                        const float qh = q * fast_sigmoid(q) * fast_exp(fminf(d, 80.f)), kh = kf[m] * fast_exp(fminf(-d, 80.f));
+                        const f32x4 q0 = acc[ai][0][m][0], q1 = acc[ai][0][m][1], k0 = acc[ai][1][m][0], k1 = acc[ai][1][m][1];
+                        acc[ai][0][m][0] = (f32x4){q0[1], q0[2], q0[3], q1[0]}; acc[ai][0][m][1] = (f32x4){q1[1], q1[2], q1[3], qh};
+                        acc[ai][1][m][0] = (f32x4){k0[1], k0[2], k0[3], k1[0]}; acc[ai][1][m][1] = (f32x4){k1[1], k1[2], k1[3], kh}; }
+                }
+            }
+#pragma unroll
+            for (int ai = 0; ai < 2; ++ai)
+#pragma unroll
+                for (int m = 0; m < 4; ++m) { bf16_t* rowp = O + (size_t)(row0 + ai * HALF + m * 16) * ldc + cq;
+#pragma unroll
+                    for (int bj = 0; bj < 2; ++bj) { const f32x4 v0 = acc[ai][bj][m][0], v1 = acc[ai][bj][m][1];
+                        u32x4 w; w.x = cvt_pk_bf16(v0[0], v0[1]); w.y = cvt_pk_bf16(v0[2], v0[3]); w.z = cvt_pk_bf16(v1[0], v1[1]); w.w = cvt_pk_bf16(v1[2], v1[3]);
+                        *(u32x4*)(rowp + bj * 2048) = w; } }
+            return;
+        }
+        const int col0 = u.pn * BM + wc * 32 + 8 * fq, sec = u.pn >> 3;
+        if (sec == 2) {
+#pragma unroll
+            for (int ai = 0; ai < 2; ++ai)
+#pragma unroll
+                for (int m = 0; m < 4; ++m) { bf16_t* rowp = O + (size_t)(row0 + ai * HALF + m * 16) * ldc + col0;
+#pragma unroll
+                    for (int bj = 0; bj < 2; ++bj) { const f32x4 v0 = acc[ai][bj][m][0], v1 = acc[ai][bj][m][1];
+                        u32x4 w; w.x = cvt_pk_bf16(v0[0], v0[1]); w.y = cvt_pk_bf16(v0[2], v0[3]); w.z = cvt_pk_bf16(v1[0], v1[1]); w.w = cvt_pk_bf16(v1[2], v1[3]);
+                        *(u32x4*)(rowp + bj * HALF) = w; } }
+        } else if (sec == 3) {
+            f32x4 wv[2][2];
+#pragma unroll
+            for (int bj = 0; bj < 2; ++bj) { wv[bj][0] = *(const f32x4*)(anw + (col0 - 6144) + bj * HALF); wv[bj][1] = *(const f32x4*)(anw + (col0 - 6144) + bj * HALF + 4); }
+#pragma unroll
+            for (int ai = 0; ai < 2; ++ai)
+#pragma unroll
+                for (int m = 0; m < 4; ++m) { bf16_t* rowp = O + (size_t)(row0 + ai * HALF + m * 16) * ldc + col0;
+#pragma unroll
+                    for (int bj = 0; bj < 2; ++bj) { f32x4 v0 = acc[ai][bj][m][0], v1 = acc[ai][bj][m][1];
+#pragma unroll
+                        for (int j = 0; j < 4; ++j) { v0[j] = v0[j] * fast_sigmoid(v0[j]) * wv[bj][0][j]; v1[j] = v1[j] * fast_sigmoid(v1[j]) * wv[bj][1][j]; }
+                        u32x4 w; w.x = cvt_pk_bf16(v0[0], v0[1]); w.y = cvt_pk_bf16(v0[2], v0[3]); w.z = cvt_pk_bf16(v1[0], v1[1]); w.w = cvt_pk_bf16(v1[2], v1[3]);
+                        *(u32x4*)(rowp + bj * HALF) = w; } }
+        } else {
+#pragma unroll
+            for (int ai = 0; ai < 2; ++ai)
+#pragma unroll
+                for (int m = 0; m < 4; ++m) { const int row = row0 + ai * HALF + m * 16; bf16_t* rowp = O + (size_t)row * ldc + col0; float s = 0.f, q = 0.f;
+#pragma unroll
+                    for (int bj = 0; bj < 2; ++bj) { const f32x4 v0 = acc[ai][bj][m][0], v1 = acc[ai][bj][m][1];
+                        const f32x2 a = gelu_pk((f32x2){v0[0], v0[1]}), b = gelu_pk((f32x2){v0[2], v0[3]}), c = gelu_pk((f32x2){v1[0], v1[1]}), d = gelu_pk((f32x2){v1[2], v1[3]});
+                        s += (a.x + a.y) + (b.x + b.y) + (c.x + c.y) + (d.x + d.y);
+                        q += (a.x * a.x + a.y * a.y) + (b.x * b.x + b.y * b.y) + (c.x * c.x + c.y * c.y) + (d.x * d.x + d.y * d.y);
+                        u32x4 w; w.x = cvt_pk_bf16(a.x, a.y); w.y = cvt_pk_bf16(b.x, b.y); w.z = cvt_pk_bf16(c.x, c.y); w.w = cvt_pk_bf16(d.x, d.y);
+                        *(u32x4*)(rowp + bj * HALF) = w; }
+                    if (sec == 5) { s += __shfl_xor(s, 16); s += __shfl_xor(s, 32); q += __shfl_xor(q, 16); q += __shfl_xor(q, 32);
+                        if (fq == 0) { atomicAdd(vstat + 2 * row, s); atomicAdd(vstat + 2 * row + 1, q); } } }
+        }
     }
 };
 template <class Epi, class Sched, bool ALIGN_EPI = false, bool SP2 = false>
@@ -234,6 +318,9 @@
 constexpr size_t MiB = 1u << 20;
 constexpr size_t WS_CTL = 0, CTL_ZERO_BYTES = 1 * MiB;
 constexpr size_t WS_LB = 1 * MiB;
+constexpr size_t WS_RS2 = 1 * MiB + 65536;
+constexpr size_t WS_VSTAT = 1 * MiB + 131072;
+constexpr size_t WS_WSPB = 1 * MiB + 524288;
 constexpr size_t WS_WIN = 2 * MiB;
 constexpr size_t WS_WOUT = 98 * MiB;
 constexpr size_t WS_WGU = 130 * MiB;
@@ -345,10 +432,13 @@
     }
     __syncthreads();
 }
-__device__ __forceinline__ void p0_transpose_item(const float* W, int K, int N, bf16* WT, int k0, int n0, int drow0, LAS float* scr, int lane) {
+__device__ __forceinline__ void p0_transpose_item(const float* W, int K, int N, bf16* WT, int k0, int n0, int drow0, LAS float* scr, int lane, const float* kscale = nullptr) {
     float v[32];
 #pragma unroll
     for (int i = 0; i < 32; ++i) { const int kk = 2 * i + (lane >> 5); v[i] = W[(size_t)(k0 + kk) * N + n0 + (lane & 31)]; }
+    if (kscale) {
+#pragma unroll
+        for (int i = 0; i < 32; ++i) { const int kk = 2 * i + (lane >> 5); v[i] *= kscale[k0 + kk]; } }
 #pragma unroll
     for (int i = 0; i < 32; ++i) { const int kk = 2 * i + (lane >> 5); scr[kk * 33 + (lane & 31)] = v[i]; }
     LDS_WAIT(); asm volatile("" ::: "memory");
@@ -385,88 +475,75 @@
 #pragma unroll
     for (int j = 0; j < 16; ++j) p[64 * j] = v[j];
 }
-template <int MODE> __device__ __forceinline__ void row_pass(const bf16* Ab, const float* Xin, float* Xout, bf16* Hb, const float* w1, const float* w2, int gw, int ngw, int lane) {
+template <int MODE> __device__ __forceinline__ void row_pass(const bf16* Ab, const float* Xin, float* Xout, bf16* Hb, const float* w1, float* rs, int gw, int ngw, int lane) {
     for (int m = gw; m < M; m += ngw) {
         asm volatile("" ::: "memory");
         v2u ap[16]; f32x4 x[16];
         { const GAS v2u* p = (const GAS v2u*)(Ab + (size_t)m * D) + lane;
 #pragma unroll
           for (int j = 0; j < 16; ++j) ap[j] = p[64 * j]; }
-        load_row_f32(Xin + (size_t)m * D, lane, x);
+        if (MODE == 0) load_row_f32(Xin + (size_t)m * D, lane, x); else load_row_bf16(Hb + (size_t)m * D, lane, x);
         float s = 0.f;
 #pragma unroll
         for (int j = 0; j < 16; ++j) { const float a0 = bf_lo(ap[j].x), a1 = bf_hi(ap[j].x), a2 = bf_lo(ap[j].y), a3 = bf_hi(ap[j].y); s += (a0 * a0 + a1 * a1) + (a2 * a2 + a3 * a3); }
         const float r1 = rsqrtf(wave_sum(s) * (1.0f / D) + EPS);
         asm volatile("" ::: "memory");
-        const GAS f32x4* wp1 = (const GAS f32x4*)w1 + lane;
-#pragma unroll
-        for (int j = 0; j < 16; ++j) { const f32x4 w = wp1[64 * j]; const f32x4 a = (f32x4){bf_lo(ap[j].x), bf_hi(ap[j].x), bf_lo(ap[j].y), bf_hi(ap[j].y)}; x[j] = x[j] + a * r1 * w; }
-        store_row_f32(Xout + (size_t)m * D, lane, x);
-        if (MODE == 0) {
-            const float r2 = rsqrtf(row_sumsq(x) * (1.0f / D) + EPS);
-            asm volatile("" ::: "memory");
-            const GAS f32x4* wp2 = (const GAS f32x4*)w2 + lane;
-#pragma unroll
-            for (int j = 0; j < 16; ++j) x[j] = x[j] * r2 * wp2[64 * j];
-            store_row_bf16(Hb + (size_t)m * D, lane, x);
-        } else if (MODE == 1) {
-            store_row_bf16(Hb + (size_t)m * D, lane, x);
-        }
+        const GAS f32x4* wp1 = (const GAS f32x4*)w1 + lane; GAS f32x4* xo = (GAS f32x4*)(Xout + (size_t)m * D) + lane; GAS v2u* ho = (GAS v2u*)(Hb + (size_t)m * D) + lane;
+        float s2 = 0.f;
+#pragma unroll
+        for (int jg = 0; jg < 16; jg += 4) {
+#pragma unroll
+            for (int j = jg; j < jg + 4; ++j) { const f32x4 w = wp1[64 * j]; const f32x4 a = (f32x4){bf_lo(ap[j].x), bf_hi(ap[j].x), bf_lo(ap[j].y), bf_hi(ap[j].y)}; const f32x4 y = x[j] + a * r1 * w;
+                if (MODE == 2) xo[64 * j] = y; else { v2u o; o.x = pk2(y.x, y.y); o.y = pk2(y.z, y.w); ho[64 * j] = o; }
+                if (MODE == 0) s2 += (y.x * y.x + y.y * y.y) + (y.z * y.z + y.w * y.w); }
+            asm volatile("" ::: "memory"); }
+        if (MODE == 0) { const float r2 = rsqrtf(wave_sum(s2) * (1.0f / D) + EPS); if (lane == 0) rs[m] = r2; }
     }
 }
 
 #define MFMA32(a, b, c) __builtin_amdgcn_mfma_f32_32x32x16_bf16((a), (b), (c), 0, 0, 0)
 __device__ __forceinline__ int crow(int reg, int h) { return (reg & 3) + 8 * (reg >> 2) + 4 * h; }
-constexpr int QH_OFF = 0, KH_OFF = 17408, KHT_OFF = 34816, VT_OFF = 53248, AM_OFF = 71680, ST_OFF = 80896, SEG_OFF = 115712, OL_OFF = 0;
+constexpr int QH_OFF = 0, KH_OFF = 17408, KHT_OFF = 34816, VT_OFF = 53248, AM_OFF = 71680, ST_OFF = 80896, OL_OFF = 0;
 constexpr int LDQ = 272  , LDT = 144  , LDO = 528  ;
-static_assert(SEG_OFF + 2048 <= RING_BYTES && 64 * LDO <= KHT_OFF, "hgrn2 LDS map");
-
-__device__ __forceinline__ void hgrn2_unit(LAS unsigned char* L, const bf16* proj, const float* lbv, const float* anw, bf16* mixin, int b, int h, int tid) {
+static_assert(ST_OFF + 128 * LDQ <= RING_BYTES && 64 * LDO <= KHT_OFF, "hgrn2 LDS map");
+
+__device__ __forceinline__ void hgrn2_unit(LAS unsigned char* L, const bf16* proj, const float* RE, bf16* mixin, int b, int h, int tid) {
     const int lane = tid & 63, wave = __builtin_amdgcn_readfirstlane(tid >> 6), r32 = lane & 31, hh = lane >> 5;
-    const int k = tid & 127, seg = tid >> 7;
-    const float lb = lbv[HD * h + k], oml = 1.0f - lb;
+    const int trow = tid >> 3, c16 = tid & 7;
     for (int e = tid; e < 1024; e += 512) { const int t = e >> 5, s = 32 + (e & 31); *(LAS bf16*)(L + AM_OFF + t * LDT + s * 2) = (bf16)0; }
     f32x16 S0, S1;
 #pragma unroll
     for (int i = 0; i < 16; ++i) { S0[i] = 0.f; S1[i] = 0.f; }
     const int svi = wave >> 1, ski = 2 * (wave & 1);
     const int oti = wave >> 2, ovi = wave & 3;
-    const LAS float* sg = (const LAS float*)(L + SEG_OFF);
+    const int kk0 = 32 * ski + r32, kk1 = kk0 + 32;
+    const size_t tok0 = (size_t)b * T;
+    const bf16* prow = proj + (tok0 + trow) * NIN + HD * h + 16 * c16;
+    const bf16* prow2 = proj + (tok0 + lane) * NIN + HD * h + 16 * wave;
+    const float* rep = RE + (size_t)(b * (T / 64)) * 2048 + HD * h;
+    v4u tq0, tq1, tk0, tk1, tv0, tv1; float pr0, pr1, pe0, pe1, ce0 = 0.f, ce1 = 0.f;
+#define HG_LOAD(nn) do { const bf16* p_ = prow2 + (size_t)(nn) * 64 * NIN; \
+        tq0 = *(const GAS v4u*)(p_ + C_Q); tq1 = *(const GAS v4u*)(p_ + C_Q + 8); tk0 = *(const GAS v4u*)(p_ + C_F); tk1 = *(const GAS v4u*)(p_ + C_F + 8); \
+        tv0 = *(const GAS v4u*)(p_ + C_I); tv1 = *(const GAS v4u*)(p_ + C_I + 8); \
+        const float* r_ = rep + (size_t)(nn) * 2048; pr0 = r_[kk0]; pr1 = r_[kk1]; pe0 = r_[(size_t)(M / 64) * 2048 + kk0]; pe1 = r_[(size_t)(M / 64) * 2048 + kk1]; } while (0)
+    HG_LOAD(0);
     for (int n = 0; n < T / 64; ++n) {
-        const size_t row0 = (size_t)b * T + 64 * n;
-        const bf16* pr = proj + (row0 + 16 * seg) * NIN + HD * h + k;
-        float qv[16], bl[16], kf[16]; unsigned iv[16];
-#pragma unroll
-        for (int i = 0; i < 16; ++i) { qv[i] = bf2f(pr[(size_t)i * NIN + C_Q]); bl[i] = bf2f(pr[(size_t)i * NIN + C_F]); iv[i] = pr[(size_t)i * NIN + C_I]; }
-        float cum = 0.f;
-#pragma unroll
-        for (int i = 0; i < 16; ++i) { const float f = lb + oml * sigmoidf_(bl[i]); cum += __logf(fmaxf(f, 1e-30f)); bl[i] = cum; kf[i] = 1.0f - f; qv[i] = qv[i] * sigmoidf_(qv[i]); }
-        *(LAS float*)(L + SEG_OFF + (seg * 128 + k) * 4) = cum;
-        { v4u w0, w1; w0.x = iv[0] | (iv[1] << 16); w0.y = iv[2] | (iv[3] << 16); w0.z = iv[4] | (iv[5] << 16); w0.w = iv[6] | (iv[7] << 16);
-          w1.x = iv[8] | (iv[9] << 16); w1.y = iv[10] | (iv[11] << 16); w1.z = iv[12] | (iv[13] << 16); w1.w = iv[14] | (iv[15] << 16);
-          LAS v4u* vt = (LAS v4u*)(L + VT_OFF + k * LDT + 32 * seg); vt[0] = w0; vt[1] = w1; }
-        __syncthreads();
-        {
-            const float t0 = sg[k], t1 = sg[128 + k], t2 = sg[256 + k];
-            const float off = (seg > 0 ? t0 : 0.f) + (seg > 1 ? t1 : 0.f) + (seg > 2 ? t2 : 0.f);
-            const float r = t0 + t1;
-            unsigned kt[16];
-#pragma unroll
-            for (int i = 0; i < 16; ++i) { const float bt = off + bl[i];
-                const float qh = qv[i] * __expf(fminf(bt - r, 80.f)), kh = kf[i] * __expf(fminf(r - bt, 80.f));
-                const unsigned kb = f2bf(kh); kt[i] = kb;
-                *(LAS bf16*)(L + QH_OFF + (16 * seg + i) * LDQ + k * 2) = (bf16)f2bf(qh);
-                *(LAS bf16*)(L + KH_OFF + (16 * seg + i) * LDQ + k * 2) = (bf16)kb; }
-            v4u w0, w1; w0.x = kt[0] | (kt[1] << 16); w0.y = kt[2] | (kt[3] << 16); w0.z = kt[4] | (kt[5] << 16); w0.w = kt[6] | (kt[7] << 16);
-            w1.x = kt[8] | (kt[9] << 16); w1.y = kt[10] | (kt[11] << 16); w1.z = kt[12] | (kt[13] << 16); w1.w = kt[14] | (kt[15] << 16);
-            LAS v4u* kp = (LAS v4u*)(L + KHT_OFF + k * LDT + 32 * seg); kp[0] = w0; kp[1] = w1;
-        }
-        const int kk0 = 32 * ski + r32, kk1 = kk0 + 32;
-        const float er0 = __expf(sg[kk0] + sg[128 + kk0]), er1 = __expf(sg[kk1] + sg[128 + kk1]);
-        const float ee0 = __expf(sg[256 + kk0] + sg[384 + kk0]), ee1 = __expf(sg[256 + kk1] + sg[384 + kk1]);
+        const size_t row0 = tok0 + 64 * n;
+        *(LAS v4u*)(L + QH_OFF + lane * LDQ + 32 * wave) = tq0; *(LAS v4u*)(L + QH_OFF + lane * LDQ + 32 * wave + 16) = tq1;
+        *(LAS v4u*)(L + KH_OFF + lane * LDQ + 32 * wave) = tk0; *(LAS v4u*)(L + KH_OFF + lane * LDQ + 32 * wave + 16) = tk1;
+        {   const unsigned kw[8] = {tk0.x, tk0.y, tk0.z, tk0.w, tk1.x, tk1.y, tk1.z, tk1.w}, vw[8] = {tv0.x, tv0.y, tv0.z, tv0.w, tv1.x, tv1.y, tv1.z, tv1.w};
+#pragma unroll
+            for (int j = 0; j < 8; ++j) {
+                *(LAS bf16*)(L + KHT_OFF + (16 * wave + 2 * j) * LDT + lane * 2) = (bf16)(kw[j] & 0xffffu); *(LAS bf16*)(L + KHT_OFF + (16 * wave + 2 * j + 1) * LDT + lane * 2) = (bf16)(kw[j] >> 16);
+                *(LAS bf16*)(L + VT_OFF + (16 * wave + 2 * j) * LDT + lane * 2) = (bf16)(vw[j] & 0xffffu); *(LAS bf16*)(L + VT_OFF + (16 * wave + 2 * j + 1) * LDT + lane * 2) = (bf16)(vw[j] >> 16); } }
+        const v4u gq0 = *(const GAS v4u*)(prow + (size_t)n * 64 * NIN + C_G), gq1 = *(const GAS v4u*)(prow + (size_t)n * 64 * NIN + C_G + 8);
+        float er0 = __expf(pr0 + ce0), er1 = __expf(pr1 + ce1);
+        ce0 = pe0; ce1 = pe1;
+        asm volatile("" : "+v"(er0), "+v"(er1), "+v"(ce0), "+v"(ce1));
 #pragma unroll
         for (int i = 0; i < 16; ++i) { S0[i] *= er0; S1[i] *= er1; const int v = 32 * svi + crow(i, hh);
             *(LAS bf16*)(L + ST_OFF + v * LDQ + kk0 * 2) = (bf16)f2bf(S0[i]); *(LAS bf16*)(L + ST_OFF + v * LDQ + kk1 * 2) = (bf16)f2bf(S1[i]); }
+        if (n + 1 < T / 64) HG_LOAD(n + 1);
         __syncthreads();
         f32x16 O;
 #pragma unroll
@@ -479,8 +556,6 @@
             const bf16x8 b0 = *(const LAS bf16x8*)(L + KHT_OFF + (32 * ski + r32) * LDT + 32 * ss + 16 * hh);
             const bf16x8 b1 = *(const LAS bf16x8*)(L + KHT_OFF + (32 * ski + 32 + r32) * LDT + 32 * ss + 16 * hh);
             S0 = MFMA32(a, b0, S0); S1 = MFMA32(a, b1, S1); }
-#pragma unroll
-        for (int i = 0; i < 16; ++i) { S0[i] *= ee0; S1[i] *= ee1; }
         if (wave < 3) {
             const int ti = wave ? 1 : 0, si = (wave == 2) ? 1 : 0;
             f32x16 Sc;
@@ -501,84 +576,73 @@
         for (int i = 0; i < 16; ++i) { const int t = 32 * oti + crow(i, hh), v = 32 * ovi + r32; *(LAS float*)(L + OL_OFF + t * LDO + v * 4) = O[i]; }
         __syncthreads();
         {
-            const int t = tid >> 3, c = tid & 7;
-            const LAS f32x4* op = (const LAS f32x4*)(L + OL_OFF + t * LDO + c * 64);
+            const LAS f32x4* op = (const LAS f32x4*)(L + OL_OFF + trow * LDO + c16 * 64);
             f32x4 o4[4]; float ssq = 0.f;
 #pragma unroll
             for (int q = 0; q < 4; ++q) { o4[q] = op[q]; ssq += (o4[q].x * o4[q].x + o4[q].y * o4[q].y) + (o4[q].z * o4[q].z + o4[q].w * o4[q].w); }
             ssq += __shfl_xor(ssq, 1); ssq += __shfl_xor(ssq, 2); ssq += __shfl_xor(ssq, 4);
             const float rstd = rsqrtf(ssq * (1.0f / HD) + EPS);
-            const GAS v4u* gp = (const GAS v4u*)(proj + (row0 + t) * NIN + C_G + HD * h + 16 * c);
-            const GAS f32x4* wp = (const GAS f32x4*)(anw + HD * h + 16 * c);
-            GAS v4u* dst = (GAS v4u*)(mixin + (row0 + t) * D + HD * h + 16 * c);
-#pragma unroll
-            for (int half = 0; half < 2; ++half) { const v4u g = gp[half]; const f32x4 wa = wp[2 * half], wb = wp[2 * half + 1]; const f32x4 oa = o4[2 * half], ob = o4[2 * half + 1];
-                float gv[8] = {bf_lo(g.x), bf_hi(g.x), bf_lo(g.y), bf_hi(g.y), bf_lo(g.z), bf_hi(g.z), bf_lo(g.w), bf_hi(g.w)};
-                float ov[8] = {oa.x * wa.x, oa.y * wa.y, oa.z * wa.z, oa.w * wa.w, ob.x * wb.x, ob.y * wb.y, ob.z * wb.z, ob.w * wb.w};
-#pragma unroll
-                for (int j = 0; j < 8; ++j) ov[j] = ov[j] * rstd * gv[j] * sigmoidf_(gv[j]);
-                v4u w; w.x = pk2(ov[0], ov[1]); w.y = pk2(ov[2], ov[3]); w.z = pk2(ov[4], ov[5]); w.w = pk2(ov[6], ov[7]); dst[half] = w; }
+            GAS v4u* dst = (GAS v4u*)(mixin + (row0 + trow) * D + HD * h + 16 * c16);
+#pragma unroll
+            for (int half = 0; half < 2; ++half) { const v4u g = half ? gq1 : gq0; const f32x4 oa = o4[2 * half], ob = o4[2 * half + 1];
+                v4u w; w.x = pk2(oa.x * rstd * bf_lo(g.x), oa.y * rstd * bf_hi(g.x)); w.y = pk2(oa.z * rstd * bf_lo(g.y), oa.w * rstd * bf_hi(g.y));
+                w.z = pk2(ob.x * rstd * bf_lo(g.z), ob.y * rstd * bf_hi(g.z)); w.w = pk2(ob.z * rstd * bf_lo(g.w), ob.w * rstd * bf_hi(g.w)); dst[half] = w; }
         }
         __syncthreads();
     }
-}
-
-constexpr int GA_OFF = 0, GV_OFF = 34816, GS_OFF = 69632;
-__device__ __forceinline__ void gmlp_unit(LAS unsigned char* L, const bf16* proj, const float* lnw, const float* lnb, const float* wsp, const float* bsp, bf16* mixin, int b, int n, int tid) {
+#undef HG_LOAD
+}
+
+constexpr int GA_OFF = 0, GV_OFF = 34816, ZL_OFF = 0;
+static_assert(128 * LDO <= 2 * 34816, "gmlp LDS map");
+__device__ __forceinline__ void gmlp_unit(LAS unsigned char* L, const bf16* proj, const float* vstat, const float* lnw, const float* lnb, const bf16* wspb, const float* bsp, bf16* mixin, int b, int n, int g, int tid) {
     const int lane = tid & 63, wave = __builtin_amdgcn_readfirstlane(tid >> 6), r32 = lane & 31, hh = lane >> 5;
     const size_t row0 = (size_t)b * T + 128 * n;
-    LAS float* stat = (LAS float*)(L + GS_OFF);
-    for (int rr = 0; rr < 16; ++rr) { const int row = 16 * wave + rr;
-        const GAS v4u* vp = (const GAS v4u*)(proj + (row0 + row) * NIN + C_V) + lane;
-        float x[32]; float s = 0.f;
-#pragma unroll
-        for (int j = 0; j < 4; ++j) { const v4u w = vp[64 * j];
-            x[8 * j + 0] = gelu1(bf_lo(w.x)); x[8 * j + 1] = gelu1(bf_hi(w.x)); x[8 * j + 2] = gelu1(bf_lo(w.y)); x[8 * j + 3] = gelu1(bf_hi(w.y));
-            x[8 * j + 4] = gelu1(bf_lo(w.z)); x[8 * j + 5] = gelu1(bf_hi(w.z)); x[8 * j + 6] = gelu1(bf_lo(w.w)); x[8 * j + 7] = gelu1(bf_hi(w.w)); }
-#pragma unroll
-        for (int j = 0; j < 32; ++j) s += x[j];
-        const float mean = wave_sum(s) * (1.0f / AW); float d2 = 0.f;
-#pragma unroll
-        for (int j = 0; j < 32; ++j) { const float d = x[j] - mean; d2 += d * d; }
-        const float rstd = rsqrtf(wave_sum(d2) * (1.0f / AW) + EPS);
-        if (lane == 0) { stat[2 * row] = mean; stat[2 * row + 1] = rstd; } }
+    const int tr = tid >> 2, dq = tid & 3;
+    {
+        const GAS v4u* wp = (const GAS v4u*)(wspb + ((size_t)g * 128 + tr) * 128 + 32 * dq);
+        LAS v4u* dst = (LAS v4u*)(L + GA_OFF + tr * LDQ + 64 * dq);
+        const v4u w0 = wp[0], w1 = wp[1], w2 = wp[2], w3 = wp[3];
+        dst[0] = w0; dst[1] = w1; dst[2] = w2; dst[3] = w3;
+    }
+    {
+        const size_t row = row0 + tr;
+        const float sm = vstat[2 * row], sq = vstat[2 * row + 1];
+        const float mean = sm * (1.0f / AW), var = fmaxf(sq * (1.0f / AW) - mean * mean, 0.f), rstd = rsqrtf(var + EPS);
+        const GAS v4u* vp = (const GAS v4u*)(proj + row * NIN + C_V + 128 * g + 32 * dq);
+        const GAS f32x4* lw = (const GAS f32x4*)(lnw + 128 * g + 32 * dq); const GAS f32x4* lb4 = (const GAS f32x4*)(lnb + 128 * g + 32 * dq);
+        LAS bf16* dst = (LAS bf16*)(L + GV_OFF + (32 * dq) * LDQ + tr * 2);
+#pragma unroll
+        for (int q = 0; q < 4; ++q) { const v4u w = vp[q]; const f32x4 wa = lw[2 * q], wb = lw[2 * q + 1], ba = lb4[2 * q], bb = lb4[2 * q + 1];
+            const float xv[8] = {bf_lo(w.x), bf_hi(w.x), bf_lo(w.y), bf_hi(w.y), bf_lo(w.z), bf_hi(w.z), bf_lo(w.w), bf_hi(w.w)};
+            const float wv[8] = {wa.x, wa.y, wa.z, wa.w, wb.x, wb.y, wb.z, wb.w}, bv[8] = {ba.x, ba.y, ba.z, ba.w, bb.x, bb.y, bb.z, bb.w};
+#pragma unroll
+            for (int j = 0; j < 8; ++j) *(LAS bf16*)((LAS unsigned char*)dst + (8 * q + j) * LDQ) = (bf16)f2bf((xv[j] - mean) * rstd * wv[j] + bv[j]); }
+    }
     __syncthreads();
     const int ti = wave >> 1, di0 = 2 * (wave & 1);
-    for (int g = 0; g < 16; ++g) {
-        {
-            const int t = tid >> 2, sq = tid & 3;
-            const GAS f32x4* wp = (const GAS f32x4*)(wsp + ((size_t)g * 128 + t) * 128 + 32 * sq);
-            LAS v4u* dst = (LAS v4u*)(L + GA_OFF + t * LDQ + 64 * sq);
-#pragma unroll
-            for (int q2 = 0; q2 < 4; ++q2) { const f32x4 a = wp[2 * q2], c = wp[2 * q2 + 1]; const int s0 = 32 * sq + 8 * q2;
-                v4u w; w.x = pk2(s0 + 0 <= t ? a.x : 0.f, s0 + 1 <= t ? a.y : 0.f); w.y = pk2(s0 + 2 <= t ? a.z : 0.f, s0 + 3 <= t ? a.w : 0.f);
-                w.z = pk2(s0 + 4 <= t ? c.x : 0.f, s0 + 5 <= t ? c.y : 0.f); w.w = pk2(s0 + 6 <= t ? c.z : 0.f, s0 + 7 <= t ? c.w : 0.f); dst[q2] = w; }
-        }
-        {
-            const int d = tid & 127, seg = tid >> 7, c = 128 * g + d; const float lw = lnw[c], lbb = lnb[c];
-            const bf16* vp = proj + (row0 + 32 * seg) * NIN + C_V + c;
-            unsigned y[32];
-#pragma unroll
-            for (int i = 0; i < 32; ++i) { const float raw = bf2f(vp[(size_t)i * NIN]); const int s = 32 * seg + i;
-                y[i] = f2bf((gelu1(raw) - stat[2 * s]) * stat[2 * s + 1] * lw + lbb); }
-            LAS v4u* dst = (LAS v4u*)(L + GV_OFF + d * LDQ + 64 * seg);
-#pragma unroll
-            for (int q = 0; q < 4; ++q) { v4u w; w.x = y[8 * q] | (y[8 * q + 1] << 16); w.y = y[8 * q + 2] | (y[8 * q + 3] << 16); w.z = y[8 * q + 4] | (y[8 * q + 5] << 16); w.w = y[8 * q + 6] | (y[8 * q + 7] << 16); dst[q] = w; }
-        }
-        __syncthreads();
-        f32x16 Z0, Z1;
-#pragma unroll
-        for (int i = 0; i < 16; ++i) { Z0[i] = 0.f; Z1[i] = 0.f; }
-        for (int ss = 0; ss < 2 * ti + 2; ++ss) { const bf16x8 a = *(const LAS bf16x8*)(L + GA_OFF + (32 * ti + r32) * LDQ + 32 * ss + 16 * hh);
-            const bf16x8 b0 = *(const LAS bf16x8*)(L + GV_OFF + (32 * di0 + r32) * LDQ + 32 * ss + 16 * hh);
-            const bf16x8 b1 = *(const LAS bf16x8*)(L + GV_OFF + (32 * di0 + 32 + r32) * LDQ + 32 * ss + 16 * hh);
-            Z0 = MFMA32(a, b0, Z0); Z1 = MFMA32(a, b1, Z1); }
-#pragma unroll
-        for (int i = 0; i < 16; ++i) { const int t = 32 * ti + crow(i, hh); const float bs = bsp[g * 128 + t];
-            const bf16* up = proj + (row0 + t) * NIN + C_U + 128 * g + 32 * di0 + r32; bf16* op = mixin + (row0 + t) * D + AW + 128 * g + 32 * di0 + r32;
-            op[0] = (bf16)f2bf(gelu1(bf2f(up[0])) * (Z0[i] + bs)); op[32] = (bf16)f2bf(gelu1(bf2f(up[32])) * (Z1[i] + bs)); }
-        __syncthreads();
-    }
+    f32x16 Z0, Z1;
+#pragma unroll
+    for (int i = 0; i < 16; ++i) { Z0[i] = 0.f; Z1[i] = 0.f; }
+    for (int ss = 0; ss < 2 * ti + 2; ++ss) { const bf16x8 a = *(const LAS bf16x8*)(L + GA_OFF + (32 * ti + r32) * LDQ + 32 * ss + 16 * hh);
+        const bf16x8 b0 = *(const LAS bf16x8*)(L + GV_OFF + (32 * di0 + r32) * LDQ + 32 * ss + 16 * hh);
+        const bf16x8 b1 = *(const LAS bf16x8*)(L + GV_OFF + (32 * di0 + 32 + r32) * LDQ + 32 * ss + 16 * hh);
+        Z0 = MFMA32(a, b0, Z0); Z1 = MFMA32(a, b1, Z1); }
+    __syncthreads();
+#pragma unroll
+    for (int i = 0; i < 16; ++i) { const int t = 32 * ti + crow(i, hh); const float bs = bsp[g * 128 + t];
+        *(LAS float*)(L + ZL_OFF + t * LDO + (32 * di0 + r32) * 4) = Z0[i] + bs; *(LAS float*)(L + ZL_OFF + t * LDO + (32 * di0 + 32 + r32) * 4) = Z1[i] + bs; }
+    __syncthreads();
+    {
+        const LAS f32x4* zp = (const LAS f32x4*)(L + ZL_OFF + tr * LDO + 128 * dq);
+        const GAS v4u* up = (const GAS v4u*)(proj + (row0 + tr) * NIN + C_U + 128 * g + 32 * dq);
+        GAS v4u* op = (GAS v4u*)(mixin + (row0 + tr) * D + AW + 128 * g + 32 * dq);
+#pragma unroll
+        for (int q = 0; q < 4; ++q) { const v4u uw = up[q]; const f32x4 za = zp[2 * q], zb = zp[2 * q + 1];
+            v4u o; o.x = pk2(bf_lo(uw.x) * za.x, bf_hi(uw.x) * za.y); o.y = pk2(bf_lo(uw.y) * za.z, bf_hi(uw.y) * za.w);
+            o.z = pk2(bf_lo(uw.z) * zb.x, bf_hi(uw.z) * zb.y); o.w = pk2(bf_lo(uw.w) * zb.z, bf_hi(uw.w) * zb.w); op[q] = o; }
+    }
+    __syncthreads();
 }
 struct Args { const float* in[20]; float* out; unsigned char* ws; };
 __global__ void __launch_bounds__(NWAVES * 64, 2) hymba_fwd(Args args) {
@@ -594,7 +658,7 @@
     const float* w_out = args.in[10]; const float* post_mix_w = args.in[11]; const float* pre_ffn_w = args.in[12]; const float* w_gate = args.in[13]; const float* w_up = args.in[14];
     const float* w_down = args.in[15]; const float* post_ffn_w = args.in[16]; const float* w_ple = args.in[17]; const float* w_pg = args.in[18]; const float* post_ple_w = args.in[19];
     float* out = args.out;
-    float* lbv = (float*)(ws + WS_LB);
+    float* lbv = (float*)(ws + WS_LB); float* rs2 = (float*)(ws + WS_RS2); float* vstat = (float*)(ws + WS_VSTAT); bf16* WSPB = (bf16*)(ws + WS_WSPB); bf16* PW = (bf16*)out; float* RE = out + (size_t)32 * 1024 * 1024;
     bf16* Win_t = (bf16*)(ws + WS_WIN); bf16* Wout_t = (bf16*)(ws + WS_WOUT); bf16* Wgu_t = (bf16*)(ws + WS_WGU); bf16* Wdn_t = (bf16*)(ws + WS_WDN);
     bf16* Wpg_t = (bf16*)(ws + WS_WPG); bf16* Wple_t = (bf16*)(ws + WS_WPLE);
     bf16* HB = (bf16*)(ws + WS_H); bf16* PROJ = (bf16*)(ws + WS_PROJ); bf16* PB = (bf16*)(ws + WS_PB); bf16* FFB = (bf16*)(ws + WS_FF);
@@ -606,18 +670,18 @@
     {
         FRESH_IDS();
         LAS float* scr = (LAS float*)(L + wave * 16384);
-        constexpr int I_IN = (D / 64) * (NIN / 32), I_OUT = (D / 64) * (D / 32), I_G = (D / 64) * (FF / 32), I_DN = (FF / 64) * (D / 32), I_PG = I_OUT, I_PLE = (PLE / 64) * (D / 32);
-        constexpr int NITEMS = I_IN + I_OUT + 2 * I_G + I_DN + I_PG + I_PLE;
+        constexpr int I_IN = (D / 64) * (NIN / 32), I_OUT = (D / 64) * (D / 32), I_PLE = (PLE / 64) * (D / 32);
+        constexpr int NITEMS = I_IN + I_OUT + I_PLE;
         for (int it = gw; it < NITEMS; it += NGW) {
             int r = it;
-            if (r < I_IN) { const int nb = NIN / 32; p0_transpose_item(w_in, D, NIN, Win_t, 64 * (r / nb), 32 * (r % nb), 32 * (r % nb), scr, lane); continue; } r -= I_IN;
+            if (r < I_IN) { const int nb = NIN / 32, n0 = 32 * (r % nb);
+                const int dr = n0 < 2048 ? 256 * (n0 >> 7) + (n0 & 127) : (n0 < 4096 ? 256 * ((n0 - 2048) >> 7) + 128 + (n0 & 127) : n0);
+                p0_transpose_item(w_in, D, NIN, Win_t, 64 * (r / nb), n0, dr, scr, lane); continue; } r -= I_IN;
             if (r < I_OUT) { const int nb = D / 32; p0_transpose_item(w_out, D, D, Wout_t, 64 * (r / nb), 32 * (r % nb), 32 * (r % nb), scr, lane); continue; } r -= I_OUT;
-            if (r < I_G) { const int nb = FF / 32, n0 = 32 * (r % nb); p0_transpose_item(w_gate, D, FF, Wgu_t, 64 * (r / nb), n0, 256 * (n0 >> 7) + (n0 & 127), scr, lane); continue; } r -= I_G;
-            if (r < I_G) { const int nb = FF / 32, n0 = 32 * (r % nb); p0_transpose_item(w_up, D, FF, Wgu_t, 64 * (r / nb), n0, 256 * (n0 >> 7) + 128 + (n0 & 127), scr, lane); continue; } r -= I_G;
-            if (r < I_DN) { const int nb = D / 32; p0_transpose_item(w_down, FF, D, Wdn_t, 64 * (r / nb), 32 * (r % nb), 32 * (r % nb), scr, lane); continue; } r -= I_DN;
-            if (r < I_PG) { const int nb = D / 32; p0_transpose_item(w_pg, D, D, Wpg_t, 64 * (r / nb), 32 * (r % nb), 32 * (r % nb), scr, lane); continue; } r -= I_PG;
             { const int nb = D / 32; p0_transpose_item(w_ple, PLE, D, Wple_t, 64 * (r / nb), 32 * (r % nb), 32 * (r % nb), scr, lane); }
         }
+        for (int e = blockIdx.x * (NWAVES * 64) + tid; e < 16 * 128 * 128; e += G * NWAVES * 64) { const int tt = (e >> 7) & 127, ss = e & 127; WSPB[e] = (bf16)f2bf(ss <= tt ? w_sp[e] : 0.f); }
+        for (int e = blockIdx.x * (NWAVES * 64) + tid; e < 2 * M; e += G * NWAVES * 64) vstat[e] = 0.f;
         for (int m = gw; m < M; m += NGW) {
             asm volatile("" ::: "memory");
             f32x4 v[16]; load_row_f32(x + (size_t)m * D, lane, v);
@@ -636,15 +700,32 @@
 
     {
         pg8::Gemm g{HB, Win_t, M, NIN, D}; pg8::StaticOrder S; S.init(M, NIN, G, (int)blockIdx.x);
-        pg8::EpiBf16<0> E{PROJ, NIN, nullptr, 0, 0, 1.f};
-        pg8::gemm_phase<pg8::EpiBf16<0>, pg8::StaticOrder, true, true>(L, g, S, E);
-    }
-    xcd_barrier(bar);
-
-    for (int u = blockIdx.x; u < 192; u += G) {
+        pg8::EpiProj E{PROJ, NIN, vstat, lbv, a_norm_w, RE};
+        pg8::gemm_phase<pg8::EpiProj, pg8::StaticOrder, true, true>(L, g, S, E);
+    }
+    xcd_barrier(bar);
+
+    if (blockIdx.x < 64) {
         FRESH_IDS();
-        if (u < 64) hgrn2_unit(L, PROJ, lbv, a_norm_w, HB, u >> 4, u & 15, tid);
-        else gmlp_unit(L, PROJ, ln_w, ln_b, w_sp, b_sp, HB, (u - 64) >> 5, (u - 64) & 31, tid);
+        hgrn2_unit(L, PROJ, RE, HB, blockIdx.x >> 4, blockIdx.x & 15, tid);
+    } else {
+        const int cb = blockIdx.x - 64, GB = G - 64;
+        {   FRESH_IDS();
+            for (int u = cb; u < BATCH * 32 * 16; u += GB) gmlp_unit(L, PROJ, vstat, ln_w, ln_b, WSPB, b_sp, HB, u >> 9, (u >> 4) & 31, u & 15, tid); }
+        {   pg8::Gemm g{PB, Wple_t, M, D, PLE}; pg8::StaticOrder S; S.init(M, D, GB, cb);
+            pg8::EpiBf16<0> E{PW, D, nullptr, 0, 0, 1.f};
+            pg8::gemm_phase<pg8::EpiBf16<0>, pg8::StaticOrder, true, true>(L, g, S, E); }
+        {   FRESH_IDS();
+            LAS float* scr = (LAS float*)(L + wave * 16384);
+            constexpr int I_G = (D / 64) * (FF / 32), I_DN = (FF / 64) * (D / 32), I_PG = (D / 64) * (D / 32), NITEMS = 2 * I_G + I_DN + I_PG;
+            for (int it = cb * NWAVES + wave; it < NITEMS; it += GB * NWAVES) {
+                int r = it;
+                if (r < I_G) { const int nb = FF / 32, n0 = 32 * (r % nb); p0_transpose_item(w_gate, D, FF, Wgu_t, 64 * (r / nb), n0, 256 * (n0 >> 7) + (n0 & 127), scr, lane, pre_ffn_w); continue; } r -= I_G;
+                if (r < I_G) { const int nb = FF / 32, n0 = 32 * (r % nb); p0_transpose_item(w_up, D, FF, Wgu_t, 64 * (r / nb), n0, 256 * (n0 >> 7) + 128 + (n0 & 127), scr, lane, pre_ffn_w); continue; } r -= I_G;
+                if (r < I_DN) { const int nb = D / 32; p0_transpose_item(w_down, FF, D, Wdn_t, 64 * (r / nb), 32 * (r % nb), 32 * (r % nb), scr, lane); continue; } r -= I_DN;
+                { const int nb = D / 32; p0_transpose_item(w_pg, D, D, Wpg_t, 64 * (r / nb), 32 * (r % nb), 32 * (r % nb), scr, lane); }
+            }
+        }
     }
     xcd_barrier(bar);
 
@@ -654,12 +735,12 @@
         pg8::gemm_phase<pg8::EpiBf16<0>, pg8::StaticOrder, true, true>(L, g, S, E);
     }
     xcd_barrier(bar);
-    { FRESH_IDS(); row_pass<0>(PROJ, x, out, HB, post_mix_w, pre_ffn_w, gw, NGW, lane); }
+    { FRESH_IDS(); row_pass<0>(PROJ, x, nullptr, HB, post_mix_w, rs2, gw, NGW, lane); }
     xcd_barrier(bar);
 
     {
         pg8::Gemm g{HB, Wgu_t, M, NGU, D}; pg8::StaticOrder S; S.init(M, NGU, G, (int)blockIdx.x);
-        pg8::EpiSwiGLU E{PROJ, FF};
+        pg8::EpiSwiGLU E{PROJ, FF, rs2};
         pg8::gemm_phase<pg8::EpiSwiGLU, pg8::StaticOrder, true, true>(L, g, S, E);
     }
     xcd_barrier(bar);
@@ -670,22 +751,16 @@
         pg8::gemm_phase<pg8::EpiBf16<0>, pg8::StaticOrder, true, true>(L, g, S, E);
     }
     xcd_barrier(bar);
-    { FRESH_IDS(); row_pass<1>(FFB, out, out, HB, post_ffn_w, nullptr, gw, NGW, lane); }
-    xcd_barrier(bar);
-
-    {
-        pg8::Gemm g{PB, Wple_t, M, D, PLE}; pg8::StaticOrder S; S.init(M, D, G, (int)blockIdx.x);
-        pg8::EpiBf16<0> E{PROJ, D, nullptr, 0, 0, 1.f};
-        pg8::gemm_phase<pg8::EpiBf16<0>, pg8::StaticOrder, true, true>(L, g, S, E);
-    }
-    VM_WAIT(); __syncthreads();
+    { FRESH_IDS(); row_pass<1>(FFB, nullptr, nullptr, HB, post_ffn_w, nullptr, gw, NGW, lane); }
+    xcd_barrier(bar);
+
     {
         pg8::Gemm g{HB, Wpg_t, M, D, D}; pg8::StaticOrder S; S.init(M, D, G, (int)blockIdx.x);
-        pg8::EpiPleGate E{PROJ, D};
+        pg8::EpiPleGate E{PW, PROJ, D};
         pg8::gemm_phase<pg8::EpiPleGate, pg8::StaticOrder, true, true>(L, g, S, E);
     }
     xcd_barrier(bar);
-    { FRESH_IDS(); row_pass<2>(PROJ, out, out, nullptr, post_ple_w, nullptr, gw, NGW, lane); }
+    { FRESH_IDS(); row_pass<2>(PROJ, nullptr, out, HB, post_ple_w, nullptr, gw, NGW, lane); }
 }
 
 extern "C" void kernel_launch(void* const* d_in, const int* in_sizes, int n_in, void* d_out, int out_size, void* d_ws, size_t ws_size, hipStream_t stream) {
@@ -698,6 +773,7 @@
         if (hipOccupancyMaxActiveBlocksPerMultiprocessor(&per_cu, (const void*)hymba_fwd, NWAVES * 64, LDS_BYTES) != hipSuccess || per_cu < 1) { fprintf(stderr, "kernel_launch: occupancy query reports %d blocks per CU\n", per_cu); }
         (void)hipGetLastError();
         grid = cus;
+        if (grid < 128) { fprintf(stderr, "kernel_launch: %d CUs; this kernel deals P2 over 64 + (grid - 64) workgroups and needs a larger device\n", grid); grid = -1; return; }
     }
     if (grid < 0) return;
     if (hipMemsetAsync((char*)d_ws + WS_CTL, 0, CTL_ZERO_BYTES, stream) != hipSuccess) return;
```

Result: faster. 6.662 ms (-2.5%).
